# Performance work log

Measured on AMD Instinct MI355X. Metric: run time of the kernel, lower is better.

Reference implementation:

```python
"""Interleaved hybrid streaming-encoder trunk (chunk-causal, CHUNK = 64 frames).

Layer i uses token mixer (i mod 2): 0 -> S5 diagonal complex state-space layer,
1 -> RetNet multi-scale retention in its chunkwise-recurrent form. Every layer is
followed by a dense SwiGLU FFN. Pre-RMSNorm before every sub-layer, plain residual
adds, one final RMSNorm.

Inputs : x (BATCH, SEQ, D_MODEL) float32 plus per-layer parameters (stacked over
         the layers that use them).
Output : (BATCH, SEQ, D_MODEL).
"""
import math
import jax, jax.numpy as jnp
from jax import lax


D_MODEL = 1024
BATCH = 4
SEQ = 8192
DEPTH = 2

CHUNK = 64
N_MIXERS = 2
N_S5_LAYERS = (DEPTH + 1) // 2
N_RET_LAYERS = DEPTH // 2

S5_GROUP = 16
S5_GROUPS = D_MODEL // S5_GROUP
S5_STATE = 64
S5_DT_MIN = 1e-3
S5_DT_MAX = 1e-1

RET_QK_DIM = 256
RET_HEADS = D_MODEL // RET_QK_DIM
RET_V_DIM = 2 * RET_QK_DIM
RET_QK_WIDTH = RET_HEADS * RET_QK_DIM
RET_V_WIDTH = RET_HEADS * RET_V_DIM
RET_PROJ_WIDTH = 2 * RET_QK_WIDTH + 2 * RET_V_WIDTH
ROPE_BASE = 10000.0

FFN_HIDDEN = -(-8 * D_MODEL // (3 * 256)) * 256
NORM_EPS = 1e-6


def rmsnorm(x, g):
    xf = x.astype(jnp.float32)
    y = xf * lax.rsqrt(jnp.mean(jnp.square(xf), axis=-1, keepdims=True) + NORM_EPS)
    return (y * g.astype(jnp.float32)).astype(x.dtype)


def swiglu(u, w_gate, w_up, w_down):
    h = jax.nn.silu(u @ w_gate.astype(u.dtype)) * (u @ w_up.astype(u.dtype))
    return h @ w_down.astype(u.dtype)


def _linear_recurrence_combine(e1, e2):
    a1, b1 = e1
    a2, b2 = e2
    return a1 * a2, a2 * b1 + b2


def s5_mixer(u, lam_re, lam_im, log_step, b_re, b_im, c_re, c_im, d, glu_w, glu_b):
    f32 = jnp.float32
    bsz, seq, _ = u.shape
    uf = u.astype(f32).reshape(bsz, seq, S5_GROUPS, S5_GROUP)
    lam = lax.complex(lam_re.astype(f32), lam_im.astype(f32))
    step = jnp.exp(log_step.astype(f32))[:, None]
    lam_bar = jnp.exp(lam * step)
    b = lax.complex(b_re.astype(f32), b_im.astype(f32))
    b_bar = ((lam_bar - 1.0) / lam)[..., None] * b
    bu = jnp.einsum('blgn,gpn->blgp', uf.astype(jnp.complex64), b_bar)
    a = jnp.broadcast_to(lam_bar, (1, seq, S5_GROUPS, S5_STATE))
    _, states = lax.associative_scan(_linear_recurrence_combine, (a, bu), axis=1)
    c = lax.complex(c_re.astype(f32), c_im.astype(f32))
    y = jnp.einsum('gnp,blgp->blgn', c, states).real + d.astype(f32) * uf
    y = jax.nn.gelu(y.reshape(bsz, seq, D_MODEL))
    y = y * jax.nn.sigmoid(y @ glu_w.astype(f32) + glu_b.astype(f32))
    return y.astype(u.dtype)


def _rotary_tables(seq):
    inv_freq = 1.0 / (ROPE_BASE ** jnp.linspace(0.0, 1.0, RET_QK_DIM // 2, dtype=jnp.float32))
    ang = jnp.arange(seq, dtype=jnp.float32)[:, None] * inv_freq[None, :]
    return jnp.cos(ang)[None, :, None, :], jnp.sin(ang)[None, :, None, :]


def _apply_rotary(t, cos, sin):
    t1, t2 = jnp.split(t, 2, axis=-1)
    return jnp.concatenate([t1 * cos - t2 * sin, t1 * sin + t2 * cos], axis=-1)


def retention_mixer(u, w_qkvg, gn_w, w_o):
    f32 = jnp.float32
    bsz, seq, _ = u.shape
    n_chunks = seq // CHUNK
    proj = jnp.matmul(u, w_qkvg.astype(u.dtype)).astype(f32)
    q, k, v, g = jnp.split(proj, [RET_QK_WIDTH, 2 * RET_QK_WIDTH, 2 * RET_QK_WIDTH + RET_V_WIDTH], axis=-1)
    q = q.reshape(bsz, seq, RET_HEADS, RET_QK_DIM)
    k = k.reshape(bsz, seq, RET_HEADS, RET_QK_DIM) * (RET_QK_DIM ** -0.5)
    v = v.reshape(bsz, seq, RET_HEADS, RET_V_DIM)
    cos, sin = _rotary_tables(seq)
    q = _apply_rotary(q, cos, sin)
    k = _apply_rotary(k, cos, sin)

    log_gamma = jnp.log1p(-jnp.exp2(-5.0 - jnp.arange(RET_HEADS, dtype=f32)))
    pos = jnp.arange(CHUNK, dtype=f32)
    intra_decay = jnp.exp(log_gamma[:, None, None] * jnp.abs(pos[:, None] - pos[None, :]))
    q_decay = jnp.exp((pos[:, None] + 1.0) * log_gamma[None, :])
    k_decay = jnp.exp((CHUNK - 1.0 - pos)[:, None] * log_gamma[None, :])
    chunk_decay = jnp.exp(CHUNK * log_gamma)

    def to_chunks(t):
        return t.reshape(bsz, n_chunks, CHUNK, RET_HEADS, t.shape[-1]).swapaxes(0, 1)

    def step(state, qkv):
        qc, kc, vc = qkv
        scores = jnp.einsum('bihd,bjhd->bhij', qc, kc) * intra_decay
        o_intra = jnp.einsum('bhij,bjhe->bihe', scores, vc)
        o_cross = jnp.einsum('bihd,bhde->bihe', qc * q_decay[None, :, :, None], state)
        new_state = state * chunk_decay[None, :, None, None] + jnp.einsum(
            'bjhd,bjhe->bhde', kc * k_decay[None, :, :, None], vc)
        return new_state, o_intra + o_cross

    state0 = jnp.zeros((bsz, RET_HEADS, RET_QK_DIM, RET_V_DIM), f32)
    _, o = lax.scan(step, state0, (to_chunks(q), to_chunks(k), to_chunks(v)))
    o = o.swapaxes(0, 1).reshape(bsz, seq, RET_HEADS, RET_V_DIM)
    mean = jnp.mean(o, axis=-1, keepdims=True)
    var = jnp.mean(jnp.square(o - mean), axis=-1, keepdims=True)
    o = ((o - mean) * lax.rsqrt(var + NORM_EPS)).reshape(bsz, seq, RET_V_WIDTH) * gn_w.astype(f32)
    y = jax.nn.silu(g) * o
    return jnp.matmul(y.astype(u.dtype), w_o.astype(u.dtype))


def setup_inputs(seed: int = 0) -> dict:
    key = jax.random.key(seed)
    ks = jax.random.split(key, 24)
    f32 = jnp.float32
    nrm = lambda k, s, sc: jax.random.normal(k, s, f32) * sc
    x = jax.random.normal(ks[0], (BATCH, SEQ, D_MODEL), f32)

    s5_norm = 1.0 + nrm(ks[1], (N_S5_LAYERS, D_MODEL), 0.02)
    s5_lambda_re = -0.5 + nrm(ks[2], (N_S5_LAYERS, S5_GROUPS, S5_STATE), 0.01)
    s5_lambda_im = (math.pi * jnp.arange(S5_STATE, dtype=f32))[None, None, :] + nrm(
        ks[3], (N_S5_LAYERS, S5_GROUPS, S5_STATE), 0.01)
    s5_log_step = jax.random.uniform(ks[4], (N_S5_LAYERS, S5_GROUPS), f32,
                                     math.log(S5_DT_MIN), math.log(S5_DT_MAX))
    b_scale = (2.0 * S5_GROUP) ** -0.5
    s5_b_re = nrm(ks[5], (N_S5_LAYERS, S5_GROUPS, S5_STATE, S5_GROUP), b_scale)
    s5_b_im = nrm(ks[6], (N_S5_LAYERS, S5_GROUPS, S5_STATE, S5_GROUP), b_scale)
    c_scale = S5_STATE ** -0.5
    s5_c_re = nrm(ks[7], (N_S5_LAYERS, S5_GROUPS, S5_GROUP, S5_STATE), c_scale)
    s5_c_im = nrm(ks[8], (N_S5_LAYERS, S5_GROUPS, S5_GROUP, S5_STATE), c_scale)
    s5_d = nrm(ks[9], (N_S5_LAYERS, S5_GROUPS, S5_GROUP), 1.0)
    s5_glu_w = nrm(ks[10], (N_S5_LAYERS, D_MODEL, D_MODEL), D_MODEL ** -0.5)
    s5_glu_b = nrm(ks[11], (N_S5_LAYERS, D_MODEL), 0.01)

    ret_norm = 1.0 + nrm(ks[12], (N_RET_LAYERS, D_MODEL), 0.02)
    ret_w_qkvg = nrm(ks[13], (N_RET_LAYERS, D_MODEL, RET_PROJ_WIDTH), D_MODEL ** -0.5)
    ret_gn_w = 1.0 + nrm(ks[14], (N_RET_LAYERS, RET_V_WIDTH), 0.02)
    ret_w_o = nrm(ks[15], (N_RET_LAYERS, RET_V_WIDTH, D_MODEL), RET_V_WIDTH ** -0.5)

    ffn_norm = 1.0 + nrm(ks[16], (DEPTH, D_MODEL), 0.02)
    ffn_w_gate = nrm(ks[17], (DEPTH, D_MODEL, FFN_HIDDEN), D_MODEL ** -0.5)
    ffn_w_up = nrm(ks[18], (DEPTH, D_MODEL, FFN_HIDDEN), D_MODEL ** -0.5)
    ffn_w_down = nrm(ks[19], (DEPTH, FFN_HIDDEN, D_MODEL), FFN_HIDDEN ** -0.5)
    final_norm = 1.0 + nrm(ks[20], (D_MODEL,), 0.02)
    return {'x': x, 's5_norm': s5_norm, 's5_lambda_re': s5_lambda_re, 's5_lambda_im': s5_lambda_im,
            's5_log_step': s5_log_step, 's5_b_re': s5_b_re, 's5_b_im': s5_b_im,
            's5_c_re': s5_c_re, 's5_c_im': s5_c_im, 's5_d': s5_d,
            's5_glu_w': s5_glu_w, 's5_glu_b': s5_glu_b,
            'ret_norm': ret_norm, 'ret_w_qkvg': ret_w_qkvg, 'ret_gn_w': ret_gn_w, 'ret_w_o': ret_w_o,
            'ffn_norm': ffn_norm, 'ffn_w_gate': ffn_w_gate, 'ffn_w_up': ffn_w_up,
            'ffn_w_down': ffn_w_down, 'final_norm': final_norm}


def reference(x, s5_norm, s5_lambda_re, s5_lambda_im, s5_log_step, s5_b_re, s5_b_im,
              s5_c_re, s5_c_im, s5_d, s5_glu_w, s5_glu_b,
              ret_norm, ret_w_qkvg, ret_gn_w, ret_w_o,
              ffn_norm, ffn_w_gate, ffn_w_up, ffn_w_down, final_norm):
    for i in range(DEPTH):
        j = i // N_MIXERS
        if i % N_MIXERS == 0:
            x = x + s5_mixer(rmsnorm(x, s5_norm[j]), s5_lambda_re[j], s5_lambda_im[j],
                             s5_log_step[j], s5_b_re[j], s5_b_im[j], s5_c_re[j], s5_c_im[j],
                             s5_d[j], s5_glu_w[j], s5_glu_b[j])
        else:
            x = x + retention_mixer(rmsnorm(x, ret_norm[j]), ret_w_qkvg[j], ret_gn_w[j], ret_w_o[j])
        x = x + swiglu(rmsnorm(x, ffn_norm[i]), ffn_w_gate[i], ffn_w_up[i], ffn_w_down[i])
    return rmsnorm(x, final_norm)
```

## Files before the change

kernel.hip:

```cpp
#include <hip/hip_runtime.h>
#include <hip/hip_cooperative_groups.h>
#include <cstdio>
#include <cstdint>
#define MK_MODE 3
#define LAS __attribute__((address_space(3)))
#define GAS __attribute__((address_space(1)))
namespace mk {
typedef unsigned short bf16;
typedef short bf16x8 __attribute__((ext_vector_type(8)));
typedef short s16x4 __attribute__((ext_vector_type(4)));
typedef float f32x4 __attribute__((ext_vector_type(4)));
typedef unsigned u32x4 __attribute__((ext_vector_type(4)));
typedef unsigned u32x2 __attribute__((ext_vector_type(2)));
typedef __bf16 bf2_t __attribute__((ext_vector_type(2)));
typedef float f2_t __attribute__((ext_vector_type(2)));

constexpr int T = 32768, D = 1024, L = 8192, FF = 2816, PW = 6144, NWAVES = 8, NTHREADS = 512;
constexpr float EPS = 1e-6f;
constexpr float LOG2_ROPE = 13.287712379549449f;

constexpr size_t MiB = (size_t)1 << 20;
constexpr size_t WS_CTL = 0;
constexpr size_t WS_SSQ = 1 * MiB;
constexpr size_t WS_WGLU = 8 * MiB;
constexpr size_t WS_WGU0 = 10 * MiB, WS_WGU1 = 21 * MiB;
constexpr size_t WS_WDN0 = 32 * MiB, WS_WDN1 = 38 * MiB;
constexpr size_t WS_WQKVG = 44 * MiB;
constexpr size_t WS_WO = 56 * MiB;
constexpr size_t WS_XB = 64 * MiB;
constexpr size_t WS_PP = 64 * MiB;
constexpr size_t WS_U = 128 * MiB, WS_YG = 192 * MiB, WS_S5C = 256 * MiB;
constexpr size_t WS_H = 128 * MiB;
constexpr size_t WS_Q = 128 * MiB, WS_K = 192 * MiB, WS_VD = 256 * MiB, WS_SG = 384 * MiB;
constexpr size_t WS_END = 512 * MiB;
constexpr int S5C_TILES = 0, S5C_WIN = 16384, S5C_WOUT = 16384 + 65536, S5C_A16 = 16384 + 2 * 65536, S5C_STRIDE = S5C_A16 + 512;

constexpr int LDS_BYTES = 147456;

__device__ __forceinline__ unsigned pk2(float lo, float hi) { f2_t v = {lo, hi}; return __builtin_bit_cast(unsigned, __builtin_convertvector(v, bf2_t)); }
__device__ __forceinline__ float bf_lo(unsigned u) { return __uint_as_float(u << 16); }
__device__ __forceinline__ float bf_hi(unsigned u) { return __uint_as_float(u & 0xffff0000u); }
__device__ __forceinline__ float fast_sigmoid(float z) { return __builtin_amdgcn_rcpf(1.0f + __expf(-z)); }
__device__ __forceinline__ float fast_silu(float z) { return z * fast_sigmoid(z); }
__device__ __forceinline__ float log2_gamma(int h) { return log1pf(-exp2f(-5.0f - (float)h)) * 1.4426950408889634f; }
__device__ __forceinline__ void sincos_rev(float x, float& s, float& c) {
    const float hi = x * 0.15915494309189535f;
    const float lo = fmaf(x, 0.15915494309189535f, -hi) + x * 6.4206383e-9f;
    const float fr = (hi - rintf(hi)) + lo;
    s = __builtin_amdgcn_sinf(fr); c = __builtin_amdgcn_cosf(fr);
}
__device__ __forceinline__ float gelu_tanh(float y) {
    const float z = 0.7978845608028654f * (y + 0.044715f * y * y * y);
    const float e = __expf(2.0f * z);
    return 0.5f * y * (2.0f - 2.0f * __builtin_amdgcn_rcpf(e + 1.0f));
}
__device__ __forceinline__ float wave_sum(float v) {
#pragma unroll
    for (int o = 1; o < 64; o <<= 1) v += __shfl_xor(v, o);
    return v;
}
}
namespace mk {
typedef GAS unsigned gu32;
#define RLX_AGENT __ATOMIC_RELAXED, __HIP_MEMORY_SCOPE_AGENT
#define XB_TMO      128
#define XB_XCNT(j)  (256  + 64 * (j))
#define XB_XSUB(j)  (1280 + 64 * (j))
#define XB_XGEN(j)  (2304 + 64 * (j))
#define XB_TOP      3328
#define XB_TOPGEN   3392
#define XCD_BAR_WORDS 3456
#define XB_SPIN_CAP (1u << 18)

__device__ __forceinline__ unsigned xb_ld(unsigned* p)              { return __hip_atomic_load(p, __ATOMIC_RELAXED, __HIP_MEMORY_SCOPE_AGENT); }
__device__ __forceinline__ unsigned xb_add(unsigned* p, unsigned v) { return __hip_atomic_fetch_add(p, v, __ATOMIC_RELAXED, __HIP_MEMORY_SCOPE_AGENT); }
__device__ __forceinline__ unsigned xb_xcc_id() { return (unsigned)__builtin_amdgcn_s_getreg((3 << 11) | 20) & 0xFu; }
#define XB_SPIN(cond, bar) do { unsigned _sp = 0; while (cond) { __builtin_amdgcn_s_sleep(1); \
    if ((++_sp & 255u) == 0u) { if (xb_ld(&(bar)[XB_TMO])) break; if (_sp > XB_SPIN_CAP) { atomicAdd(&(bar)[XB_TMO], 1u); break; } } } } while (0)

struct XcdBarrier {
    unsigned* bar; unsigned x;
    volatile LAS unsigned* st;
};

__device__ __forceinline__ XcdBarrier xcd_barrier_post(unsigned* bar, volatile LAS unsigned* st) {
    XcdBarrier b; b.bar = bar; b.x = xb_xcc_id(); b.st = st;
    if (threadIdx.x == 0) (void)xb_add(&bar[XB_XCNT(b.x)], 1u);
    return b;
}
__device__ __forceinline__ void xcd_barrier_complete(unsigned* bar, unsigned x, unsigned& nloc, unsigned& nx) {
    const unsigned G = gridDim.x * gridDim.y * gridDim.z;
    unsigned sum, cnt, mine, sp = 0u;
    for (;;) {
        sum = 0u; cnt = 0u; mine = 0u;
#pragma unroll
        for (unsigned j = 0; j < 16; ++j) { const unsigned c = xb_ld(&bar[XB_XCNT(j)]); sum += c; cnt += (c > 0u) ? 1u : 0u; mine = (j == x) ? c : mine; }
        if (sum == G) break;
        __builtin_amdgcn_s_sleep(1);
        if ((++sp & 255u) == 0u) { if (xb_ld(&bar[XB_TMO])) break; if (sp > XB_SPIN_CAP) { atomicAdd(&bar[XB_TMO], 1u); break; } }
    }
    nloc = mine > 0u ? mine : 1u; nx = cnt > 0u ? cnt : 1u;
}

__device__ __forceinline__ void xcd_barrier(const XcdBarrier& b) {
    asm volatile("s_waitcnt vmcnt(0)" ::: "memory");
    __syncthreads();
    if (threadIdx.x == 0) {
        unsigned* bar = b.bar;
        __builtin_amdgcn_s_waitcnt(0);
        unsigned nloc = b.st[0], nx = b.st[1];
        if (nloc == 0u) { xcd_barrier_complete(bar, b.x, nloc, nx); b.st[0] = nloc; b.st[1] = nx; }
        const unsigned old = xb_add(&bar[XB_XSUB(b.x)], 1u);
        const unsigned gen = old / nloc;
        if (old + 1u == (gen + 1u) * nloc) {
            __builtin_amdgcn_fence(__ATOMIC_RELEASE, "agent");
            asm volatile("s_waitcnt vmcnt(0)" ::: "memory");
            const unsigned og = xb_add(&bar[XB_TOP], 1u);
            const unsigned tg = og / nx;
            if (og + 1u == (tg + 1u) * nx) xb_add(&bar[XB_TOPGEN], 1u);
            else XB_SPIN(xb_ld(&bar[XB_TOPGEN]) == tg, bar);
            __builtin_amdgcn_fence(__ATOMIC_ACQUIRE, "agent");
            xb_add(&bar[XB_XGEN(b.x)], 1u);
            asm volatile("s_waitcnt vmcnt(0)" ::: "memory");
        } else {
            XB_SPIN(xb_ld(&bar[XB_XGEN(b.x)]) == gen, bar);
            __builtin_amdgcn_fence(__ATOMIC_ACQUIRE, "agent");
            asm volatile("s_waitcnt vmcnt(0)" ::: "memory");
        }
    }
    __syncthreads();
}
}
namespace pg8 {
#define PG8_LAS __attribute__((address_space(3)))
typedef unsigned short bf16_t;
typedef short bf16x8 __attribute__((ext_vector_type(8)));
typedef float f32x4 __attribute__((ext_vector_type(4)));
typedef unsigned u32x4 __attribute__((ext_vector_type(4)));
constexpr int BM = 256, BK = 64, HALF = 128, HTB = HALF * BK * 2  , STAGE_BYTES = 8 * HTB, NXCD = 8, WGM = 8;

__host__ __device__ __forceinline__ int lds_byte(int r, int c) { const int st = (r >> 4) * 2 + (c >> 5), rr = r & 15, cc = c & 31, ob = rr * 64 + cc * 2; return st * 1024 + (ob ^ (((ob >> 9) & 1) << 5)); }
__host__ __device__ __forceinline__ void stage_rc(int b, int& R, int& C) { const int st = b / 1024, sb = b % 1024, swz = sb ^ (((sb >> 9) & 1) << 5); R = (st >> 1) * 16 + swz / 64; C = (st & 1) * 32 + (swz % 64) / 2; }
__host__ __device__ __forceinline__ int perm32(int rho) { const int n = rho >> 4, i = rho & 15; return 8 * (i >> 2) + 4 * n + (i & 3); }

struct Unit { int pm, pn; };
struct Gemm { const bf16_t* A; const bf16_t* Bt; int M, N, K; };

struct StaticOrder {
    int nM, nN, nwg, G, c;
    __host__ __device__ void init(int M, int N, int G_, int c_) { nM = M / BM; nN = N / BM; nwg = nM * nN; G = G_; c = c_; }
    __host__ __device__ bool next(int i, Unit& u) const {
        const long L = (long)i * G + c; if (L >= nwg) return false;
        int wgid = (int)L; { const int q = nwg / NXCD, r = nwg % NXCD, xcd = wgid % NXCD, off = wgid / NXCD; wgid = (xcd < r ? xcd * (q + 1) : r * (q + 1) + (xcd - r) * q) + off; }
        const int nig = WGM * nN, gid = wgid / nig, fm = gid * WGM, gsz = (nM - fm) < WGM ? (nM - fm) : WGM;
        u.pm = fm + ((wgid % nig) % gsz); u.pn = (wgid % nig) / gsz; return true;
    }
    __device__ __forceinline__ void a_ready(const Unit&) const {}
    __device__ __forceinline__ void done(const Unit&) const {}
};

__device__ __forceinline__ unsigned cvt_pk_bf16(float lo, float hi) { unsigned r; asm volatile("v_cvt_pk_bf16_f32 %0, %1, %2" : "=v"(r) : "v"(lo), "v"(hi)); return r; }
typedef float f32x2 __attribute__((ext_vector_type(2)));
template <class Epi, class Sched, bool ALIGN_EPI = false, bool SP2 = false>
__device__ __forceinline__ void gemm_phase(PG8_LAS unsigned char* lds, const Gemm g, const Sched& S, const Epi& E) {
    const int tid = threadIdx.x, wid = __builtin_amdgcn_readfirstlane(tid >> 6), lane = tid & 63, wr = wid >> 2, wc = wid & 3, fr = lane & 15, fq = lane >> 4;
    const int K = g.K, nt = K / BK;
    unsigned voffA[2], voffB[2];
#pragma unroll
    for (int i = 0; i < 2; ++i) { int R, C; stage_rc(tid * 16 + i * 8192, R, C); const int Rb = Epi::PERM ? ((R & ~31) + perm32(R & 31)) : R;
        voffA[i] = (unsigned)(R * K + C) * 2u; voffB[i] = (unsigned)(Rb * K + C) * 2u; }
    const size_t kstep = (size_t)(BK * 2);
    const size_t hstep = (size_t)HALF * K * 2;
    const size_t tstep = 2 * hstep;
    const unsigned ldsw = (unsigned)wid * 1024u;
    const int aoff = lds_byte(wr * 64 + fr, fq * 8), boff = lds_byte(wc * 32 + fr, fq * 8);
#define PG8_SA(b, h) (((b) * 2 + (h)) * HTB)
#define PG8_SB(b, h) ((4 + (b) * 2 + (h)) * HTB)
#define PG8_STAGE(bufoff, gbase, voff) do { _Pragma("unroll") for (int _i = 0; _i < 2; ++_i) \
        __builtin_amdgcn_global_load_lds((const unsigned*)((const char*)(gbase) + (voff)[_i]), (PG8_LAS unsigned*)(lds + (bufoff) + ldsw + _i * 8192), 16, 0, 0); } while (0)
#define PG8_LDA(dst, b, h) do { _Pragma("unroll") for (int m = 0; m < 4; ++m) _Pragma("unroll") for (int k = 0; k < 2; ++k) dst[m][k] = *(const PG8_LAS bf16x8*)(lds + PG8_SA(b, h) + aoff + m * 2048 + k * 1024); } while (0)
#define PG8_LDB(dst, b, h) do { _Pragma("unroll") for (int n = 0; n < 2; ++n) _Pragma("unroll") for (int k = 0; k < 2; ++k) dst[n][k] = *(const PG8_LAS bf16x8*)(lds + PG8_SB(b, h) + boff + n * 2048 + k * 1024); } while (0)
#define PG8_MMA(ai, bj, At, Bt) do { __builtin_amdgcn_s_setprio(1); _Pragma("unroll") for (int m = 0; m < 4; ++m) _Pragma("unroll") for (int n = 0; n < 2; ++n) _Pragma("unroll") for (int k = 0; k < 2; ++k) \
        acc[ai][bj][m][n] = __builtin_amdgcn_mfma_f32_16x16x32_bf16(Bt[n][k], At[m][k], acc[ai][bj][m][n], 0, 0, 0); __builtin_amdgcn_s_setprio(0); } while (0)
#define PG8_WAIT_V(n) asm volatile("s_waitcnt vmcnt(" #n ")" ::: "memory")
#define PG8_WAIT_L(n) asm volatile("s_waitcnt lgkmcnt(" #n ")" ::: "memory")
#define PG8_BAR __builtin_amdgcn_s_barrier()
#define PG8_SCHED __builtin_amdgcn_sched_barrier(0)
    Unit cur, nxt; int ui = 0;
    if (!S.next(0, cur)) return;
    f32x4 acc[2][2][4][2];
#pragma unroll
    for (int a = 0; a < 2; ++a)
#pragma unroll
        for (int b = 0; b < 2; ++b)
#pragma unroll
            for (int m = 0; m < 4; ++m)
#pragma unroll
                for (int n = 0; n < 2; ++n) acc[a][b][m][n] = (f32x4){0.f, 0.f, 0.f, 0.f};
    bf16x8 At[4][2], B0[2][2], B1[2][2];
    const char* cA = (const char*)g.A + (size_t)cur.pm * tstep; const char* cB = (const char*)g.Bt + (size_t)cur.pn * tstep;
    S.a_ready(cur);
    if constexpr (SP2) {
        PG8_STAGE(PG8_SB(0, 0), cB, voffB); PG8_STAGE(PG8_SB(0, 1), cB + hstep, voffB); PG8_STAGE(PG8_SA(0, 0), cA, voffA); PG8_STAGE(PG8_SA(0, 1), cA + hstep, voffA);
        if (wr == 1) PG8_BAR;
        PG8_WAIT_V(2); PG8_BAR;
        PG8_STAGE(PG8_SB(1, 0), cB + kstep, voffB); PG8_STAGE(PG8_SA(1, 0), cA + kstep, voffA); PG8_STAGE(PG8_SB(1, 1), cB + hstep + kstep, voffB);
        PG8_WAIT_V(6); PG8_BAR;
    } else {
        PG8_STAGE(PG8_SB(0, 0), cB, voffB); PG8_STAGE(PG8_SA(0, 0), cA, voffA); PG8_STAGE(PG8_SB(0, 1), cB + hstep, voffB); PG8_STAGE(PG8_SA(0, 1), cA + hstep, voffA);
        if (wr == 1) PG8_BAR;
        PG8_WAIT_V(4); PG8_BAR;
        PG8_STAGE(PG8_SB(1, 0), cB + kstep, voffB); PG8_STAGE(PG8_SA(1, 0), cA + kstep, voffA); PG8_STAGE(PG8_SB(1, 1), cB + hstep + kstep, voffB);
        PG8_WAIT_V(6); PG8_BAR;
    }
    for (;;) {
        const bool has_next = S.next(ui + 1, nxt);
        const char* nA = has_next ? (const char*)g.A + (size_t)nxt.pm * tstep : cA; const char* nB = has_next ? (const char*)g.Bt + (size_t)nxt.pn * tstep : cB;
        for (int t = 0; t < nt; t += 2) {
            const bool last = (t == nt - 2);
            const char* a1 = cA + (size_t)(t + 1) * kstep;
            const char* a2 = last ? nA : cA + (size_t)(t + 2) * kstep; const char* b2 = last ? nB : cB + (size_t)(t + 2) * kstep;
            const char* a3 = a2 + kstep; const char* b3 = b2 + kstep;
            if (last && has_next) S.a_ready(nxt);
            if constexpr (SP2) {
            PG8_LDB(B0, 0, 0); PG8_LDB(B1, 0, 1); PG8_SCHED; PG8_LDA(At, 0, 0); PG8_STAGE(PG8_SA(1, 1), a1 + hstep, voffA);
            PG8_WAIT_V(8); PG8_WAIT_L(0); PG8_BAR; PG8_MMA(0, 0, At, B0); PG8_MMA(0, 1, At, B1); PG8_BAR; PG8_SCHED;
            PG8_LDA(At, 0, 1); PG8_STAGE(PG8_SB(0, 0), b2, voffB); PG8_STAGE(PG8_SB(0, 1), b2 + hstep, voffB); PG8_STAGE(PG8_SA(0, 0), a2, voffA);
            PG8_WAIT_V(8); PG8_WAIT_L(0); PG8_BAR; PG8_MMA(1, 0, At, B0); PG8_MMA(1, 1, At, B1); PG8_BAR; PG8_SCHED;
            PG8_LDB(B0, 1, 0); PG8_LDB(B1, 1, 1); PG8_SCHED; PG8_LDA(At, 1, 0); PG8_STAGE(PG8_SA(0, 1), a2 + hstep, voffA);
            PG8_WAIT_V(8); PG8_WAIT_L(0); PG8_BAR; PG8_MMA(0, 0, At, B0); PG8_MMA(0, 1, At, B1); PG8_BAR; PG8_SCHED;
            PG8_LDA(At, 1, 1); PG8_STAGE(PG8_SB(1, 0), b3, voffB); PG8_STAGE(PG8_SB(1, 1), b3 + hstep, voffB); PG8_STAGE(PG8_SA(1, 0), a3, voffA);
            PG8_WAIT_V(8); PG8_WAIT_L(0); PG8_BAR; PG8_MMA(1, 0, At, B0); PG8_MMA(1, 1, At, B1); PG8_BAR; PG8_SCHED;
            } else {
            PG8_LDB(B0, 0, 0); PG8_SCHED; PG8_LDA(At, 0, 0); PG8_STAGE(PG8_SA(1, 1), a1 + hstep, voffA);
            PG8_WAIT_L(8); PG8_BAR; PG8_WAIT_L(0); PG8_MMA(0, 0, At, B0); PG8_BAR; PG8_SCHED;
            PG8_LDB(B1, 0, 1); PG8_STAGE(PG8_SB(0, 0), b2, voffB);
            PG8_BAR; PG8_WAIT_L(0); PG8_MMA(0, 1, At, B1); PG8_BAR;
            PG8_LDA(At, 0, 1); PG8_STAGE(PG8_SA(0, 0), a2, voffA);
            PG8_BAR; PG8_WAIT_L(0); PG8_MMA(1, 0, At, B0); PG8_BAR; PG8_SCHED;
            PG8_STAGE(PG8_SB(0, 1), b2 + hstep, voffB);
            PG8_WAIT_V(6); PG8_BAR; PG8_MMA(1, 1, At, B1); PG8_BAR;
            PG8_LDB(B0, 1, 0); PG8_SCHED; PG8_LDA(At, 1, 0); PG8_STAGE(PG8_SA(0, 1), a2 + hstep, voffA);
            PG8_WAIT_L(8); PG8_BAR; PG8_WAIT_L(0); PG8_MMA(0, 0, At, B0); PG8_BAR; PG8_SCHED;
            PG8_LDB(B1, 1, 1); PG8_STAGE(PG8_SB(1, 0), b3, voffB);
            PG8_BAR; PG8_WAIT_L(0); PG8_MMA(0, 1, At, B1); PG8_BAR;
            PG8_LDA(At, 1, 1); PG8_STAGE(PG8_SA(1, 0), a3, voffA);
            PG8_BAR; PG8_WAIT_L(0); PG8_MMA(1, 0, At, B0); PG8_BAR; PG8_SCHED;
            PG8_STAGE(PG8_SB(1, 1), b3 + hstep, voffB);
            PG8_WAIT_V(6); PG8_BAR; PG8_MMA(1, 1, At, B1); PG8_BAR;
            }
        }
        if constexpr (ALIGN_EPI) { if (wr == 0) PG8_BAR; }
        if constexpr (!Epi::AFTER_DRAIN) { E(acc, cur, wr, wc, fr, fq); S.done(cur); }
        if (!has_next) break;
#pragma unroll
        for (int a = 0; a < 2; ++a)
#pragma unroll
            for (int b = 0; b < 2; ++b)
#pragma unroll
                for (int m = 0; m < 4; ++m)
#pragma unroll
                    for (int n = 0; n < 2; ++n) acc[a][b][m][n] = (f32x4){0.f, 0.f, 0.f, 0.f};
        cur = nxt; cA = nA; cB = nB; ++ui;
        if constexpr (ALIGN_EPI) { if (wr == 1) PG8_BAR; }
    }
    PG8_WAIT_V(0);
    if constexpr (!ALIGN_EPI) { if (wr == 0) PG8_BAR; }
    PG8_BAR;
    if constexpr (Epi::AFTER_DRAIN) { E.fused(acc, cur, wr, wc, fr, fq, lds, wid, lane); S.done(cur); }
#undef PG8_SA
#undef PG8_SB
#undef PG8_STAGE
#undef PG8_LDA
#undef PG8_LDB
#undef PG8_MMA
#undef PG8_WAIT_V
#undef PG8_WAIT_L
#undef PG8_BAR
#undef PG8_SCHED
}
}
namespace pg8 {
using mk::pk2; using mk::bf_lo; using mk::bf_hi;
__device__ __forceinline__ float row_rstd(const float* part, int r, int fq) {
    const f32x4 v = *(const f32x4*)(part + (size_t)r * 16 + 4 * fq);
    float s = (v[0] + v[1]) + (v[2] + v[3]);
    s += __shfl_xor(s, 16); s += __shfl_xor(s, 32);
    return rsqrtf(s * (1.0f / 1024.0f) + mk::EPS);
}
template <bool GLU> struct EpiResid {
    static constexpr bool PERM = true, AFTER_DRAIN = false;
    const float* xin; float* xout; bf16_t* xb; float* part; const bf16_t* Yg; const float* bias;
    __device__ __forceinline__ void operator()(const f32x4 (&acc)[2][2][4][2], const Unit& u, int wr, int wc, int fr, int fq) const {
        const int row0 = u.pm * BM + wr * 64 + fr, colb = u.pn * BM + wc * 32 + 8 * fq;
#pragma unroll
        for (int ai = 0; ai < 2; ++ai)
#pragma unroll
            for (int m = 0; m < 4; ++m) {
                const int r = row0 + ai * HALF + m * 16; float ss = 0.f;
#pragma unroll
                for (int bj = 0; bj < 2; ++bj) {
                    const size_t off = (size_t)r * 1024 + colb + bj * HALF;
                    f32x4 v0 = acc[ai][bj][m][0], v1 = acc[ai][bj][m][1];
                    if (GLU) {
                        const f32x4 b0 = *(const f32x4*)(bias + colb + bj * HALF), b1 = *(const f32x4*)(bias + colb + bj * HALF + 4);
                        const u32x4 y = *(const u32x4*)(Yg + off);
                        v0[0] = bf_lo(y[0]) * mk::fast_sigmoid(v0[0] + b0[0]); v0[1] = bf_hi(y[0]) * mk::fast_sigmoid(v0[1] + b0[1]);
                        v0[2] = bf_lo(y[1]) * mk::fast_sigmoid(v0[2] + b0[2]); v0[3] = bf_hi(y[1]) * mk::fast_sigmoid(v0[3] + b0[3]);
                        v1[0] = bf_lo(y[2]) * mk::fast_sigmoid(v1[0] + b1[0]); v1[1] = bf_hi(y[2]) * mk::fast_sigmoid(v1[1] + b1[1]);
                        v1[2] = bf_lo(y[3]) * mk::fast_sigmoid(v1[2] + b1[2]); v1[3] = bf_hi(y[3]) * mk::fast_sigmoid(v1[3] + b1[3]);
                    }
                    const f32x4 o0 = *(const f32x4*)(xin + off) + v0, o1 = *(const f32x4*)(xin + off + 4) + v1;
                    *(f32x4*)(xout + off) = o0; *(f32x4*)(xout + off + 4) = o1;
                    u32x4 w; w.x = pk2(o0[0], o0[1]); w.y = pk2(o0[2], o0[3]); w.z = pk2(o1[0], o1[1]); w.w = pk2(o1[2], o1[3]);
                    *(u32x4*)(xb + off) = w;
                    ss += (o0[0] * o0[0] + o0[1] * o0[1]) + (o0[2] * o0[2] + o0[3] * o0[3]) + (o1[0] * o1[0] + o1[1] * o1[1]) + (o1[2] * o1[2] + o1[3] * o1[3]);
                }
                ss += __shfl_xor(ss, 16); ss += __shfl_xor(ss, 32);
                if (fq == 0) part[(size_t)r * 16 + u.pn * 4 + wc] = ss;
            }
    }
};
struct EpiGateUp {
    static constexpr bool PERM = true, AFTER_DRAIN = false;
    bf16_t* H; const float* part;
    __device__ __forceinline__ void operator()(const f32x4 (&acc)[2][2][4][2], const Unit& u, int wr, int wc, int fr, int fq) const {
        const int row0 = u.pm * BM + wr * 64 + fr, col = u.pn * HALF + wc * 32 + 8 * fq;
#pragma unroll
        for (int ai = 0; ai < 2; ++ai)
#pragma unroll
            for (int m = 0; m < 4; ++m) {
                const int r = row0 + ai * HALF + m * 16; const float rs = row_rstd(part, r, fq);
                float h[8];
#pragma unroll
                for (int n = 0; n < 2; ++n)
#pragma unroll
                    for (int j = 0; j < 4; ++j) h[4 * n + j] = mk::fast_silu(acc[ai][0][m][n][j] * rs) * (acc[ai][1][m][n][j] * rs);
                u32x4 w; w.x = pk2(h[0], h[1]); w.y = pk2(h[2], h[3]); w.z = pk2(h[4], h[5]); w.w = pk2(h[6], h[7]);
                *(u32x4*)(H + (size_t)r * mk::FF + col) = w;
            }
    }
};
struct EpiProj {
    static constexpr bool PERM = true, AFTER_DRAIN = false;
    bf16_t *Q, *K, *VD, *SG; const float* part;
    __device__ __forceinline__ void operator()(const f32x4 (&acc)[2][2][4][2], const Unit& u, int wr, int wc, int fr, int fq) const {
        const int row0 = u.pm * BM + wr * 64 + fr, cin = wc * 32 + 8 * fq;
        if (u.pn < 8) {
            const int h = u.pn & 3; bf16_t* dst = (u.pn < 4 ? Q : K) + h * 256 + cin; const float sc0 = u.pn < 4 ? 1.0f : 0.0625f;
            float invf[8];
#pragma unroll
            for (int j = 0; j < 8; ++j) invf[j] = exp2f(-((float)(cin + j) * (1.0f / 127.0f)) * mk::LOG2_ROPE);
#pragma unroll
            for (int ai = 0; ai < 2; ++ai)
#pragma unroll
                for (int m = 0; m < 4; ++m) {
                    const int r = row0 + ai * HALF + m * 16; const float sc = row_rstd(part, r, fq) * sc0, pos = (float)(r & (mk::L - 1));
                    float o1[8], o2[8];
#pragma unroll
                    for (int n = 0; n < 2; ++n)
#pragma unroll
                        for (int j = 0; j < 4; ++j) { float sn, cs; mk::sincos_rev(pos * invf[4 * n + j], sn, cs);
                            const float t1 = acc[ai][0][m][n][j] * sc, t2 = acc[ai][1][m][n][j] * sc;
                            o1[4 * n + j] = t1 * cs - t2 * sn; o2[4 * n + j] = t1 * sn + t2 * cs; }
                    u32x4 w1, w2; w1.x = pk2(o1[0], o1[1]); w1.y = pk2(o1[2], o1[3]); w1.z = pk2(o1[4], o1[5]); w1.w = pk2(o1[6], o1[7]);
                    w2.x = pk2(o2[0], o2[1]); w2.y = pk2(o2[2], o2[3]); w2.z = pk2(o2[4], o2[5]); w2.w = pk2(o2[6], o2[7]);
                    *(u32x4*)(dst + (size_t)r * 1024) = w1; *(u32x4*)(dst + (size_t)r * 1024 + 128) = w2;
                }
        } else {
            const bool isv = u.pn < 16; const int ct = isv ? u.pn - 8 : u.pn - 16;
            bf16_t* dst = (isv ? VD : SG) + ct * 256 + cin; const float lg = mk::log2_gamma(ct >> 1);
#pragma unroll
            for (int ai = 0; ai < 2; ++ai)
#pragma unroll
                for (int m = 0; m < 4; ++m) {
                    const int r = row0 + ai * HALF + m * 16; const float rs = row_rstd(part, r, fq);
                    const float vs = rs * exp2f(lg * (float)(63 - (r & 63)));
#pragma unroll
                    for (int bj = 0; bj < 2; ++bj) {
                        float o[8];
#pragma unroll
                        for (int n = 0; n < 2; ++n)
#pragma unroll
                            for (int j = 0; j < 4; ++j) { const float a = acc[ai][bj][m][n][j]; o[4 * n + j] = isv ? a * vs : mk::fast_silu(a * rs); }
                        u32x4 w; w.x = pk2(o[0], o[1]); w.y = pk2(o[2], o[3]); w.z = pk2(o[4], o[5]); w.w = pk2(o[6], o[7]);
                        *(u32x4*)(dst + (size_t)r * 2048 + bj * HALF) = w;
                    }
                }
        }
    }
};
}
namespace mk {
#define MFMA16(a, b, c) __builtin_amdgcn_mfma_f32_16x16x32_bf16((a), (b), (c), 0, 0, 0)
#define LDS_WAIT() asm volatile("s_waitcnt lgkmcnt(0)" ::: "memory")

struct Frame {
    LAS unsigned char* lds;
    int tid, lane, wave, G;
    const float* const* in; float* out; unsigned char* ws;
};

__device__ __forceinline__ void transpose_item(const float* W, int K, int N, const float* gain, bf16* WT, int mode, int item, LAS float* scr, int lane) {
    const int nblk = N / 32, kb = item / nblk, nb = item % nblk, k0 = 64 * kb, n0 = 32 * nb;
#pragma unroll 8
    for (int i = 0; i < 32; ++i) { const int kk = 2 * i + (lane >> 5); float v = W[(size_t)(k0 + kk) * N + n0 + (lane & 31)]; if (gain) v *= gain[k0 + kk]; scr[kk * 33 + (lane & 31)] = v; }
    LDS_WAIT(); asm volatile("" ::: "memory");
    const int c = lane & 7;
    const int r0 = (mode == 0) ? n0 : ((n0 >> 7) * 256 + (mode == 2 ? 128 : 0) + (n0 & 127));
#pragma unroll
    for (int j = 0; j < 4; ++j) { const int n = (lane >> 3) + 8 * j; const LAS float* s = scr + (8 * c) * 33 + n;
        u32x4 o; o.x = pk2(s[0 * 33], s[1 * 33]); o.y = pk2(s[2 * 33], s[3 * 33]); o.z = pk2(s[4 * 33], s[5 * 33]); o.w = pk2(s[6 * 33], s[7 * 33]);
        *(u32x4*)(WT + (size_t)(r0 + n) * K + k0 + 8 * c) = o; }
    LDS_WAIT(); asm volatile("" ::: "memory");
}
__device__ __forceinline__ void p0_weights(Frame& F) {
    LAS float* scr = (LAS float*)(F.lds + F.wave * 8448);
    const int gw = blockIdx.x * NWAVES + F.wave, NGW = F.G * NWAVES;
    constexpr int I_GLU = 16 * 32, I_GU = 16 * 88, I_DN = 44 * 32, I_QK = 16 * 192, I_WO = 32 * 32;
    constexpr int NITEMS = I_GLU + 2 * (2 * I_GU + I_DN) + I_QK + I_WO;
    unsigned char* ws = F.ws;
    for (int it = gw; it < NITEMS; it += NGW) {
        int r = it;
        if (r < I_GLU) { transpose_item(F.in[10], D, D, nullptr, (bf16*)(ws + WS_WGLU), 0, r, scr, F.lane); continue; } r -= I_GLU;
        bool done = false;
#pragma unroll
        for (int l = 0; l < 2; ++l) {
            if (done) break;
            bf16* gu = (bf16*)(ws + (l ? WS_WGU1 : WS_WGU0)); bf16* dn = (bf16*)(ws + (l ? WS_WDN1 : WS_WDN0));
            if (r < I_GU) { transpose_item(F.in[17] + (size_t)l * D * FF, D, FF, F.in[16] + l * D, gu, 1, r, scr, F.lane); done = true; break; } r -= I_GU;
            if (r < I_GU) { transpose_item(F.in[18] + (size_t)l * D * FF, D, FF, F.in[16] + l * D, gu, 2, r, scr, F.lane); done = true; break; } r -= I_GU;
            if (r < I_DN) { transpose_item(F.in[19] + (size_t)l * FF * D, FF, D, nullptr, dn, 0, r, scr, F.lane); done = true; break; } r -= I_DN;
        }
        if (done) continue;
        if (r < I_QK) { transpose_item(F.in[13], D, PW, F.in[12], (bf16*)(ws + WS_WQKVG), 0, r, scr, F.lane); continue; } r -= I_QK;
        transpose_item(F.in[15], 2048, D, nullptr, (bf16*)(ws + WS_WO), 0, r, scr, F.lane);
    }
}

__device__ __forceinline__ void p0_s5consts(Frame& F) {
    LAS float* ap = (LAS float*)(F.lds + 70000 - 70000 % 16);
    LAS float* bb = ap + 17 * 64 * 2;
    LAS float* cc = bb + 64 * 16 * 2;
    for (int item = blockIdx.x; item < 256; item += F.G) {
        const int g = item >> 2, part = item & 3, tid = F.tid;
        __syncthreads();
        if (tid < 64) {
            const int p = tid; const float lr = F.in[2][g * 64 + p], li = F.in[3][g * 64 + p], dt = expf(F.in[4][g]);
#pragma unroll 1
            for (int l = 0; l <= 16; ++l) { const float er = expf(lr * dt * (float)l); float sn, cs; sincos_rev(li * dt * (float)l, sn, cs); ap[(l * 64 + p) * 2] = er * cs; ap[(l * 64 + p) * 2 + 1] = er * sn; }
            const float er = expf(lr * dt); float sn, cs; sincos_rev(li * dt, sn, cs);
            const float ar = er * cs, ai = er * sn, nr = ar - 1.0f, ni = ai, den = lr * lr + li * li;
            const float fr = (nr * lr + ni * li) / den, fi = (ni * lr - nr * li) / den;
#pragma unroll 1
            for (int m = 0; m < 16; ++m) { const float br = F.in[5][(g * 64 + p) * 16 + m], bi = F.in[6][(g * 64 + p) * 16 + m]; bb[(p * 16 + m) * 2] = fr * br - fi * bi; bb[(p * 16 + m) * 2 + 1] = fr * bi + fi * br; }
        }
        for (int e = tid; e < 1024; e += NTHREADS) { cc[e * 2] = F.in[7][g * 1024 + e]; cc[e * 2 + 1] = F.in[8][g * 1024 + e]; }
        __syncthreads();
        unsigned char* sc = F.ws + WS_S5C + (size_t)g * S5C_STRIDE;
        bf16* tiles = (bf16*)(sc + S5C_TILES); bf16* win = (bf16*)(sc + S5C_WIN); bf16* wout = (bf16*)(sc + S5C_WOUT); float* a16 = (float*)(sc + S5C_A16);
        for (int e = tid; e < 1024; e += NTHREADS) {
            const int l = 4 * part + (e >> 8), n = (e >> 4) & 15, m = e & 15; float s = 0.f;
            for (int p = 0; p < 64; ++p) { const float ar = ap[(l * 64 + p) * 2], ai = ap[(l * 64 + p) * 2 + 1], br = bb[(p * 16 + m) * 2], bi = bb[(p * 16 + m) * 2 + 1];
                const float tr = ar * br - ai * bi, ti = ar * bi + ai * br; s += cc[(n * 64 + p) * 2] * tr - cc[(n * 64 + p) * 2 + 1] * ti; }
            if (l == 0 && n == m) s += F.in[9][g * 16 + n];
            const bf16 v = (bf16)(pk2(s, 0.f) & 0xffffu);
            tiles[(l * 16 + n) * 32 + m] = v;
            if (l + 1 <= 15) tiles[((l + 1) * 16 + n) * 32 + 16 + m] = v;
            if (l == 0) tiles[(0 * 16 + n) * 32 + 16 + m] = 0;
        }
        for (int e = tid; e < 8192; e += NTHREADS) {
            const int q = e >> 6, j = 4 * part + ((e >> 4) & 3), m = e & 15, p = q & 63, l = 15 - j;
            const float ar = ap[(l * 64 + p) * 2], ai = ap[(l * 64 + p) * 2 + 1], br = bb[(p * 16 + m) * 2], bi = bb[(p * 16 + m) * 2 + 1];
            const float v = q < 64 ? ar * br - ai * bi : ar * bi + ai * br;
            win[q * 256 + j * 16 + m] = (bf16)(pk2(v, 0.f) & 0xffffu);
        }
        for (int e = tid; e < 8192; e += NTHREADS) {
            const int i = 4 * part + (e >> 11), n = (e >> 7) & 15, q = e & 127, p = q & 63, l = i + 1;
            const float ar = ap[(l * 64 + p) * 2], ai = ap[(l * 64 + p) * 2 + 1], cr = cc[(n * 64 + p) * 2], ci = cc[(n * 64 + p) * 2 + 1];
            const float v = q < 64 ? cr * ar - ci * ai : -(cr * ai + ci * ar);
            wout[(i * 16 + n) * 128 + q] = (bf16)(pk2(v, 0.f) & 0xffffu);
        }
        if (part == 0 && tid < 64) { a16[tid * 2] = ap[(16 * 64 + tid) * 2]; a16[tid * 2 + 1] = ap[(16 * 64 + tid) * 2 + 1]; }
    }
}

template <int MODE> __device__ __forceinline__ void row_pass(Frame& F, const float* x, const float* g, void* dst, float* part) {
    const int gw = blockIdx.x * NWAVES + F.wave, NGW = F.G * NWAVES, lane = F.lane;
    for (int m = gw; m < T; m += NGW) {
        const f32x4* xr = (const f32x4*)(x + (size_t)m * D) + lane;
        f32x4 v[4]; float s = 0.f;
#pragma unroll
        for (int j = 0; j < 4; ++j) { v[j] = xr[64 * j]; s += (v[j][0] * v[j][0] + v[j][1] * v[j][1]) + (v[j][2] * v[j][2] + v[j][3] * v[j][3]); }
        s = wave_sum(s);
        const float rs = rsqrtf(s * (1.0f / D) + EPS);
        if (MODE == 2) {
            u32x2* o = (u32x2*)((bf16*)dst + (size_t)m * D) + lane;
#pragma unroll
            for (int j = 0; j < 4; ++j) { u32x2 w; w.x = pk2(v[j][0], v[j][1]); w.y = pk2(v[j][2], v[j][3]); o[64 * j] = w; }
            if (lane < 16) part[(size_t)m * 16 + lane] = lane == 0 ? s : 0.f;
        } else {
#pragma unroll
            for (int j = 0; j < 4; ++j) { const f32x4 gv = *((const f32x4*)g + lane + 64 * j); v[j] = v[j] * rs * gv; }
            if (MODE == 0) { u32x2* o = (u32x2*)((bf16*)dst + (size_t)m * D) + lane;
#pragma unroll
                for (int j = 0; j < 4; ++j) { u32x2 w; w.x = pk2(v[j][0], v[j][1]); w.y = pk2(v[j][2], v[j][3]); o[64 * j] = w; } }
            else { f32x4* o = (f32x4*)((float*)dst + (size_t)m * D) + lane;
#pragma unroll
                for (int j = 0; j < 4; ++j) o[64 * j] = v[j]; }
        }
    }
}

__device__ __forceinline__ void p1_s5(Frame& F) {
    constexpr int UBB = 16896, ZB_OFF = 2 * UBB, XS_OFF = ZB_OFF + 16896;
    const int tid = F.tid, w = F.wave, lane = F.lane, lr = lane & 15, lg = lane >> 4;
    for (int unit = blockIdx.x; unit < 256; unit += F.G) {
        const int xcd = unit & 7, slot = unit >> 3, g = 8 * xcd + (slot & 7), b = slot >> 3;
        const unsigned char* sc = F.ws + WS_S5C + (size_t)g * S5C_STRIDE;
        const bf16* tiles = (const bf16*)(sc + S5C_TILES); const bf16* win = (const bf16*)(sc + S5C_WIN); const bf16* wout = (const bf16*)(sc + S5C_WOUT); const float* a16 = (const float*)(sc + S5C_A16);
        const bf16* Ub = (const bf16*)(F.ws + WS_U) + (size_t)b * L * D + g * 16;
        bf16* Yb = (bf16*)(F.ws + WS_YG) + (size_t)b * L * D + g * 16;
        const int ilo = w, ihi = 15 - w;
        bf16x8 WinF[8], WoF[2][4], Tlo[4], Thi[8];
#pragma unroll
        for (int ks = 0; ks < 8; ++ks) WinF[ks] = *(const bf16x8*)(win + (16 * w + lr) * 256 + 32 * ks + 8 * lg);
#pragma unroll
        for (int ks = 0; ks < 4; ++ks) { WoF[0][ks] = *(const bf16x8*)(wout + (ilo * 16 + lr) * 128 + 32 * ks + 8 * lg); WoF[1][ks] = *(const bf16x8*)(wout + (ihi * 16 + lr) * 128 + 32 * ks + 8 * lg); }
#pragma unroll
        for (int jp = 0; jp < 4; ++jp) { const int e = ilo - 2 * jp; Tlo[jp] = *(const bf16x8*)(tiles + ((e < 0 ? 0 : e) * 16 + lr) * 32 + 8 * lg); }
#pragma unroll
        for (int jp = 0; jp < 8; ++jp) { const int e = ihi - 2 * jp; Thi[jp] = *(const bf16x8*)(tiles + ((e < 0 ? 0 : e) * 16 + lr) * 32 + 8 * lg); }
        const float a16r = a16[(lane) * 2], a16i = a16[(lane) * 2 + 1];
        float xr = 0.f, xi = 0.f;
        u32x4 ur0, ur1;
        { const bf16* up = Ub + (size_t)tid * D; ur0 = *(const u32x4*)up; ur1 = *(const u32x4*)(up + 8); }
        { LAS unsigned char* ub = F.lds + (tid >> 4) * 528 + (tid & 15) * 32; *(LAS u32x4*)ub = ur0; *(LAS u32x4*)(ub + 16) = ur1; }
        __syncthreads();
#pragma unroll 1
        for (int s = 0; s < 16; ++s) {
            LAS unsigned char* UBc = F.lds + (s & 1) * UBB; LAS unsigned char* UBn = F.lds + ((s + 1) & 1) * UBB;
            if (s + 1 < 16) { const bf16* up = Ub + (size_t)((s + 1) * 512 + tid) * D; ur0 = *(const u32x4*)up; ur1 = *(const u32x4*)(up + 8); }
            {
                f32x4 z0 = {0.f, 0.f, 0.f, 0.f}, z1 = z0;
#pragma unroll
                for (int ks = 0; ks < 8; ++ks) {
                    const LAS unsigned char* a = UBc + lr * 528 + (2 * ks + (lg >> 1)) * 32 + (lg & 1) * 16;
                    const bf16x8 u0 = *(const LAS bf16x8*)a, u1 = *(const LAS bf16x8*)(a + 16 * 528);
                    z0 = MFMA16(WinF[ks], u0, z0); z1 = MFMA16(WinF[ks], u1, z1);
                }
                LAS unsigned char* zb = F.lds + ZB_OFF + lr * 528 + (16 * w + 4 * lg) * 4;
                *(LAS f32x4*)zb = z0; *(LAS f32x4*)(zb + 16 * 528) = z1;
            }
            __syncthreads();
            if (w == 0) {
                const LAS float* zf = (const LAS float*)(F.lds + ZB_OFF); LAS bf16* xs = (LAS bf16*)(F.lds + XS_OFF);
#pragma unroll
                for (int hc = 0; hc < 2; ++hc) {
                    float zr[16], zi[16];
#pragma unroll
                    for (int c = 0; c < 16; ++c) { zr[c] = zf[(16 * hc + c) * 132 + lane]; zi[c] = zf[(16 * hc + c) * 132 + 64 + lane]; }
#pragma unroll
                    for (int c = 0; c < 16; ++c) {
                        const unsigned pk = pk2(xr, xi);
                        xs[(16 * hc + c) * 136 + lane] = (bf16)(pk & 0xffffu); xs[(16 * hc + c) * 136 + 64 + lane] = (bf16)(pk >> 16);
                        const float nr = a16r * xr - a16i * xi + zr[c], ni = a16r * xi + a16i * xr + zi[c]; xr = nr; xi = ni;
                    }
                }
            }
            if (s + 1 < 16) { LAS unsigned char* ub = UBn + (tid >> 4) * 528 + (tid & 15) * 32; *(LAS u32x4*)ub = ur0; *(LAS u32x4*)(ub + 16) = ur1; }
            __syncthreads();
#pragma unroll
            for (int ii = 0; ii < 2; ++ii) {
                const int i = ii ? ihi : ilo;
                f32x4 a0 = {0.f, 0.f, 0.f, 0.f}, a1 = a0;
#pragma unroll
                for (int jp = 0; jp < (ii ? 8 : 4); ++jp) {
                    if (jp <= (i >> 1)) {
                        const LAS unsigned char* a = UBc + lr * 528 + (2 * jp + (lg >> 1)) * 32 + (lg & 1) * 16;
                        const bf16x8 u0 = *(const LAS bf16x8*)a, u1 = *(const LAS bf16x8*)(a + 16 * 528);
                        const bf16x8 tt = ii ? Thi[jp] : Tlo[jp];
                        a0 = MFMA16(tt, u0, a0); a1 = MFMA16(tt, u1, a1);
                    }
                }
#pragma unroll
                for (int ks = 0; ks < 4; ++ks) {
                    const LAS unsigned char* a = F.lds + XS_OFF + lr * 272 + (32 * ks + 8 * lg) * 2;
                    const bf16x8 x0 = *(const LAS bf16x8*)a, x1 = *(const LAS bf16x8*)(a + 16 * 272);
                    a0 = MFMA16(WoF[ii][ks], x0, a0); a1 = MFMA16(WoF[ii][ks], x1, a1);
                }
                { u32x2 o; o.x = pk2(gelu_tanh(a0[0]), gelu_tanh(a0[1])); o.y = pk2(gelu_tanh(a0[2]), gelu_tanh(a0[3]));
                  *(u32x2*)(Yb + (size_t)(s * 512 + lr * 16 + i) * D + 4 * lg) = o; }
                { u32x2 o; o.x = pk2(gelu_tanh(a1[0]), gelu_tanh(a1[1])); o.y = pk2(gelu_tanh(a1[2]), gelu_tanh(a1[3]));
                  *(u32x2*)(Yb + (size_t)(s * 512 + (16 + lr) * 16 + i) * D + 4 * lg) = o; }
            }
        }
        __syncthreads();
    }
}

__device__ __forceinline__ void p6_scores(Frame& F) {
    const int w = F.wave, lane = F.lane, lr = lane & 15, lg = lane >> 4, it = w & 3, jh = w >> 2;
    const bf16* Q = (const bf16*)(F.ws + WS_Q); const bf16* K = (const bf16*)(F.ws + WS_K); bf16* PP = (bf16*)(F.ws + WS_PP);
    for (int unit = blockIdx.x; unit < 2048; unit += F.G) {
        const int c = unit & 127, bh = unit >> 7, b = bh >> 2, h = bh & 3; const float lg2 = log2_gamma(h);
        const size_t tokbase = (size_t)b * L + c * 64;
        bf16x8 qf[8];
#pragma unroll
        for (int ks = 0; ks < 8; ++ks) qf[ks] = *(const bf16x8*)(Q + (tokbase + 16 * it + lr) * 1024 + 256 * h + 32 * ks + 8 * lg);
#pragma unroll
        for (int jt = 0; jt < 2; ++jt) {
            f32x4 acc = {0.f, 0.f, 0.f, 0.f};
#pragma unroll
            for (int ks = 0; ks < 8; ++ks) { const bf16x8 kf = *(const bf16x8*)(K + (tokbase + 32 * jh + 16 * jt + lr) * 1024 + 256 * h + 32 * ks + 8 * lg); acc = MFMA16(kf, qf[ks], acc); }
            const int i = 16 * it + lr, j0 = 32 * jh + 16 * jt + 4 * lg; float o[4];
#pragma unroll
            for (int r = 0; r < 4; ++r) { const int j = j0 + r; const int ex = (j <= i) ? -64 : 2 * (j - i) - 64; o[r] = acc[r] * exp2f(lg2 * (float)ex); }
            u32x2 wv; wv.x = pk2(o[0], o[1]); wv.y = pk2(o[2], o[3]);
            *(u32x2*)(PP + (size_t)unit * 4096 + i * 64 + j0) = wv;
        }
    }
}

#define TR8(d0, d1, d2, d3, d4, d5, d6, d7, addr, o0, o1, o2, o3, o4, o5, o6, o7) \
    asm volatile("ds_read_b64_tr_b16 %0, %8 offset:%9\n\tds_read_b64_tr_b16 %1, %8 offset:%10\n\tds_read_b64_tr_b16 %2, %8 offset:%11\n\tds_read_b64_tr_b16 %3, %8 offset:%12\n\t" \
                 "ds_read_b64_tr_b16 %4, %8 offset:%13\n\tds_read_b64_tr_b16 %5, %8 offset:%14\n\tds_read_b64_tr_b16 %6, %8 offset:%15\n\tds_read_b64_tr_b16 %7, %8 offset:%16\n\ts_waitcnt lgkmcnt(0)" \
                 : "=&v"(d0), "=&v"(d1), "=&v"(d2), "=&v"(d3), "=&v"(d4), "=&v"(d5), "=&v"(d6), "=&v"(d7) \
                 : "v"(addr), "i"(o0), "i"(o1), "i"(o2), "i"(o3), "i"(o4), "i"(o5), "i"(o6), "i"(o7) : "memory")
#define TR4(d0, d1, d2, d3, addr, o0, o1, o2, o3) \
    asm volatile("ds_read_b64_tr_b16 %0, %4 offset:%5\n\tds_read_b64_tr_b16 %1, %4 offset:%6\n\tds_read_b64_tr_b16 %2, %4 offset:%7\n\tds_read_b64_tr_b16 %3, %4 offset:%8\n\ts_waitcnt lgkmcnt(0)" \
                 : "=&v"(d0), "=&v"(d1), "=&v"(d2), "=&v"(d3) : "v"(addr), "i"(o0), "i"(o1), "i"(o2), "i"(o3) : "memory")
__device__ __forceinline__ bf16x8 cat8(s16x4 lo, s16x4 hi) { return (bf16x8){lo[0], lo[1], lo[2], lo[3], hi[0], hi[1], hi[2], hi[3]}; }

__device__ __forceinline__ void p7_ret(Frame& F, bool probe) {
    constexpr int SBB = 16896, KBB = 33792, VBB = 5120, SB_OFF = 0, KB_OFF = 2 * SBB, VB_OFF = KB_OFF + 2 * KBB;
    const int tid = F.tid, w = F.wave, lane = F.lane, lr = lane & 15, lg = lane >> 4, it = w & 3, eh = w >> 2, dq = w & 3, q_ = lr >> 2, p_ = lr & 3;
    for (int unit = blockIdx.x; unit < 256; unit += F.G) {
        const int xcd = unit & 7, slot = unit >> 3, bh = 2 * xcd + (slot >> 4), es = slot & 15, b = bh >> 2, h = bh & 3;
        const float lg2 = log2_gamma(h), cd = exp2f(64.0f * lg2), rowscale = exp2f((float)(16 * it + lr + 1) * lg2);
        const bf16* Qp = (const bf16*)(F.ws + WS_Q) + (size_t)b * L * 1024 + 256 * h + (size_t)(16 * it + lr) * 1024 + 8 * lg;
        const bf16* Kp = (const bf16*)(F.ws + WS_K) + (size_t)b * L * 1024 + 256 * h;
        bf16* Vp = (bf16*)(F.ws + WS_VD) + (size_t)b * L * 2048 + h * 512 + es * 32;
        const bf16* Pp = (const bf16*)(F.ws + WS_PP) + (size_t)bh * 128 * 4096 + (16 * it + lr) * 64 + 8 * lg;
        f32x4 S[4];
#pragma unroll
        for (int mt = 0; mt < 4; ++mt) S[mt] = (f32x4){0.f, 0.f, 0.f, 0.f};
        u32x4 kr[4], vr = {0u, 0u, 0u, 0u}; bf16x8 qf[8], pf[2];
#define P7_LOAD(c_) do { \
            _Pragma("unroll") for (int i_ = 0; i_ < 4; ++i_) { const int id_ = tid + 512 * i_; kr[i_] = *(const u32x4*)(Kp + (size_t)((c_) * 64 + (id_ >> 5)) * 1024 + 8 * (id_ & 31)); } \
            if (tid < 256) vr = *(const u32x4*)(Vp + (size_t)((c_) * 64 + (tid >> 2)) * 2048 + 8 * (tid & 3)); \
            _Pragma("unroll") for (int ks_ = 0; ks_ < 8; ++ks_) qf[ks_] = *(const bf16x8*)(Qp + (size_t)(c_) * 64 * 1024 + 32 * ks_); \
            _Pragma("unroll") for (int ks_ = 0; ks_ < 2; ++ks_) pf[ks_] = *(const bf16x8*)(Pp + (size_t)(c_) * 4096 + 32 * ks_); } while (0)
        P7_LOAD(0);
#pragma unroll 1
        for (int c = 0; c < 128; ++c) {
            LAS unsigned char* SBc = F.lds + SB_OFF + (c & 1) * SBB; LAS unsigned char* KBc = F.lds + KB_OFF + (c & 1) * KBB; LAS unsigned char* VBc = F.lds + VB_OFF + (c & 1) * VBB;
#pragma unroll
            for (int mt = 0; mt < 4; ++mt) { u32x2 wv; wv.x = pk2(S[mt][0], S[mt][1]); wv.y = pk2(S[mt][2], S[mt][3]); *(LAS u32x2*)(SBc + (16 * eh + lr) * 528 + (64 * dq + 16 * mt + 4 * lg) * 2) = wv; }
#pragma unroll
            for (int i = 0; i < 4; ++i) { const int id = tid + 512 * i; *(LAS u32x4*)(KBc + (id >> 5) * 528 + (id & 31) * 16) = kr[i]; }
            if (tid < 256) *(LAS u32x4*)(VBc + (tid >> 2) * 80 + (tid & 3) * 16) = vr;
            bf16x8 qc[8], pc[2];
#pragma unroll
            for (int ks = 0; ks < 8; ++ks) qc[ks] = qf[ks];
            pc[0] = pf[0]; pc[1] = pf[1];
            if (c + 1 < 128) P7_LOAD(c + 1);
            __syncthreads();
            f32x4 ao = {0.f, 0.f, 0.f, 0.f};
#pragma unroll
            for (int ks = 0; ks < 8; ++ks) { const bf16x8 sf = *(const LAS bf16x8*)(SBc + (16 * eh + lr) * 528 + (32 * ks + 8 * lg) * 2); ao = MFMA16(sf, qc[ks], ao); }
            s16x4 v0, v1, v2, v3;
            { const unsigned va = (unsigned)(uintptr_t)(VBc + (8 * lg + q_) * 80 + (16 * eh + 4 * p_) * 2);
              TR4(v0, v1, v2, v3, va, 0, 4 * 80, 32 * 80, 36 * 80); }
            const bf16x8 vT0 = cat8(v0, v1), vT1 = cat8(v2, v3);
            ao = MFMA16(vT0, pc[0], ao); ao = MFMA16(vT1, pc[1], ao);
            { u32x2 wv; wv.x = pk2(ao[0] * rowscale, ao[1] * rowscale); wv.y = pk2(ao[2] * rowscale, ao[3] * rowscale);
              if (!probe) *(u32x2*)(Vp + (size_t)(c * 64 + 16 * it + lr) * 2048 + 16 * eh + 4 * lg) = wv; else asm volatile("" :: "v"(wv.x), "v"(wv.y)); }
            const unsigned ka = (unsigned)(uintptr_t)(KBc + (8 * lg + q_) * 528 + (64 * dq + 4 * p_) * 2);
#pragma unroll
            for (int ks2 = 0; ks2 < 2; ++ks2) {
                s16x4 k0, k1, k2, k3, k4, k5, k6, k7;
                if (ks2 == 0) TR8(k0, k1, k2, k3, k4, k5, k6, k7, ka, 0, 4 * 528, 32, 4 * 528 + 32, 64, 4 * 528 + 64, 96, 4 * 528 + 96);
                else TR8(k0, k1, k2, k3, k4, k5, k6, k7, ka, 32 * 528, 36 * 528, 32 * 528 + 32, 36 * 528 + 32, 32 * 528 + 64, 36 * 528 + 64, 32 * 528 + 96, 36 * 528 + 96);
                const bf16x8 vt = ks2 ? vT1 : vT0;
                if (ks2 == 0) {
#pragma unroll
                    for (int mt = 0; mt < 4; ++mt) S[mt] = S[mt] * cd;
                }
                S[0] = MFMA16(cat8(k0, k1), vt, S[0]); S[1] = MFMA16(cat8(k2, k3), vt, S[1]); S[2] = MFMA16(cat8(k4, k5), vt, S[2]); S[3] = MFMA16(cat8(k6, k7), vt, S[3]);
            }
        }
#undef P7_LOAD
        __syncthreads();
    }
}

__device__ __forceinline__ void p8_gn(Frame& F, bool probe) {
    const int gw = blockIdx.x * NWAVES + F.wave, NGW = F.G * NWAVES, lane = F.lane;
    const bf16* O = (const bf16*)(F.ws + WS_VD); bf16* SG = (bf16*)(F.ws + WS_SG); const float* gnw = F.in[14];
    for (int item = gw; item < T * 4; item += NGW) {
        const size_t off = (size_t)item * 512 + 8 * lane; const int hcol = (item & 3) * 512 + 8 * lane;
        const u32x4 ov = *(const u32x4*)(O + off), gv = *(const u32x4*)(SG + off);
        float o[8] = {bf_lo(ov.x), bf_hi(ov.x), bf_lo(ov.y), bf_hi(ov.y), bf_lo(ov.z), bf_hi(ov.z), bf_lo(ov.w), bf_hi(ov.w)};
        float sg[8] = {bf_lo(gv.x), bf_hi(gv.x), bf_lo(gv.y), bf_hi(gv.y), bf_lo(gv.z), bf_hi(gv.z), bf_lo(gv.w), bf_hi(gv.w)};
        float s = 0.f;
#pragma unroll
        for (int j = 0; j < 8; ++j) s += o[j];
        const float mean = wave_sum(s) * (1.0f / 512.0f); float q = 0.f;
#pragma unroll
        for (int j = 0; j < 8; ++j) { o[j] -= mean; q += o[j] * o[j]; }
        const float rs = rsqrtf(wave_sum(q) * (1.0f / 512.0f) + EPS);
        const f32x4 w0 = *(const f32x4*)(gnw + hcol), w1 = *(const f32x4*)(gnw + hcol + 4);
        float y[8];
#pragma unroll
        for (int j = 0; j < 8; ++j) y[j] = sg[j] * o[j] * rs * (j < 4 ? w0[j] : w1[j - 4]);
        u32x4 wv; wv.x = pk2(y[0], y[1]); wv.y = pk2(y[2], y[3]); wv.z = pk2(y[4], y[5]); wv.w = pk2(y[6], y[7]);
        if (!probe) *(u32x4*)(SG + off) = wv; else asm volatile("" :: "v"(wv.x), "v"(wv.y), "v"(wv.z), "v"(wv.w));
    }
}
}
namespace mk {
namespace cg = cooperative_groups;
enum { PH_PREP = 0, PH_S5 = 1, PH_GLU = 2, PH_GU0 = 3, PH_DN0 = 4, PH_PROJ = 5, PH_SCORE = 6, PH_REC = 7, PH_GN = 8, PH_WO = 9, PH_GU1 = 10, PH_DN1 = 11, PH_FINAL = 12, PH_ADAPT = 13 };
struct Args { const float* in[21]; float* out; unsigned char* ws; unsigned mask; unsigned flags; };

__global__ void __launch_bounds__(NTHREADS, 2) mk_fwd(Args a) {
    extern __shared__ __attribute__((aligned(16))) unsigned char lds_raw[];
    cg::grid_group grid = cg::this_grid();
    Frame F;
    F.lds = (LAS unsigned char*)lds_raw; F.tid = threadIdx.x; F.lane = F.tid & 63; F.wave = __builtin_amdgcn_readfirstlane(F.tid >> 6); F.G = gridDim.x;
    F.in = a.in; F.out = a.out; F.ws = a.ws;
    unsigned char* ws = a.ws; const unsigned mask = a.mask; const bool probe = (a.flags & 1u) != 0u;
    float* RX = probe ? (float*)(ws + 304 * MiB) : a.out; bf16* RXB = probe ? (bf16*)(ws + 432 * MiB) : (bf16*)(ws + WS_XB); float* RSSQ = probe ? (float*)(ws + 496 * MiB) : (float*)(ws + WS_SSQ);
    volatile LAS unsigned* MISC = (volatile LAS unsigned*)(F.lds + LDS_BYTES - 256);
    if (F.tid < 64) MISC[F.tid] = 0u;
    __syncthreads();
    XcdBarrier bar = xcd_barrier_post((unsigned*)(ws + WS_CTL) + 1024, MISC + 8);
    bool dirty = false; int nseam = 0;
#define SEAM() do { if (dirty) { if (nseam == 0) grid.sync(); else xcd_barrier(bar); ++nseam; } dirty = true; } while (0)
#define ON(p) (mask & (1u << (p)))
    bf16* XB = (bf16*)(ws + WS_XB); float* SSQ = (float*)(ws + WS_SSQ);
    typedef pg8::StaticOrder SO;

    if (ON(PH_PREP) || ON(PH_ADAPT)) {
        SEAM();
        if (ON(PH_ADAPT)) row_pass<2>(F, F.out, nullptr, XB, SSQ);
        if (ON(PH_PREP)) { p0_weights(F); p0_s5consts(F); row_pass<0>(F, a.in[0], a.in[1], ws + WS_U, nullptr); }
    }
    if (ON(PH_S5)) { SEAM(); p1_s5(F); }
    if (ON(PH_GLU)) { SEAM();
        pg8::Gemm g{(const bf16*)(ws + WS_YG), (const bf16*)(ws + WS_WGLU), T, D, D}; SO S; S.init(T, D, F.G, (int)blockIdx.x);
        pg8::EpiResid<true> E{a.in[0], RX, RXB, RSSQ, (const bf16*)(ws + WS_YG), a.in[11]};
        pg8::gemm_phase<pg8::EpiResid<true>, SO, true, true>(F.lds, g, S, E); }
#define FFN_PHASES(l) do { \
        if (ON(l ? PH_GU1 : PH_GU0)) { SEAM(); \
            pg8::Gemm g{XB, (const bf16*)(ws + (l ? WS_WGU1 : WS_WGU0)), T, 2 * FF, D}; SO S; S.init(T, 2 * FF, F.G, (int)blockIdx.x); \
            pg8::EpiGateUp E{(bf16*)(ws + WS_H), SSQ}; \
            pg8::gemm_phase<pg8::EpiGateUp, SO, true, true>(F.lds, g, S, E); } \
        if (ON(l ? PH_DN1 : PH_DN0)) { SEAM(); \
            pg8::Gemm g{(const bf16*)(ws + WS_H), (const bf16*)(ws + (l ? WS_WDN1 : WS_WDN0)), T, D, FF}; SO S; S.init(T, D, F.G, (int)blockIdx.x); \
            pg8::EpiResid<false> E{a.out, RX, RXB, RSSQ, nullptr, nullptr}; \
            pg8::gemm_phase<pg8::EpiResid<false>, SO, true, true>(F.lds, g, S, E); } } while (0)
    FFN_PHASES(0);
    if (ON(PH_PROJ)) { SEAM();
        pg8::Gemm g{XB, (const bf16*)(ws + WS_WQKVG), T, PW, D}; SO S; S.init(T, PW, F.G, (int)blockIdx.x);
        pg8::EpiProj E{(bf16*)(ws + WS_Q), (bf16*)(ws + WS_K), (bf16*)(ws + WS_VD), (bf16*)(ws + WS_SG), SSQ};
        pg8::gemm_phase<pg8::EpiProj, SO, true, true>(F.lds, g, S, E); }
    if (ON(PH_SCORE)) { SEAM(); p6_scores(F); }
    if (ON(PH_REC)) { SEAM(); p7_ret(F, probe); }
    if (ON(PH_GN)) { SEAM(); p8_gn(F, probe); }
    if (ON(PH_WO)) { SEAM();
        pg8::Gemm g{(const bf16*)(ws + WS_SG), (const bf16*)(ws + WS_WO), T, D, 2048}; SO S; S.init(T, D, F.G, (int)blockIdx.x);
        pg8::EpiResid<false> E{a.out, RX, RXB, RSSQ, nullptr, nullptr};
        pg8::gemm_phase<pg8::EpiResid<false>, SO, true, true>(F.lds, g, S, E); }
    FFN_PHASES(1);
#undef FFN_PHASES
    if (ON(PH_FINAL)) { SEAM(); row_pass<1>(F, a.out, a.in[20], RX, nullptr); }
#undef SEAM
#undef ON
}

static int g_grid = 0;
inline void launch(void* const* d_in, void* d_out, void* d_ws, unsigned mask, hipStream_t stream, unsigned flags = 0) {
    if (g_grid == 0) {
        int dev = 0, cus = 0, per_cu = 0;
        hipGetDevice(&dev); hipDeviceGetAttribute(&cus, hipDeviceAttributeMultiprocessorCount, dev);
        hipFuncSetAttribute((const void*)mk_fwd, hipFuncAttributeMaxDynamicSharedMemorySize, LDS_BYTES);
        hipOccupancyMaxActiveBlocksPerMultiprocessor(&per_cu, (const void*)mk_fwd, NTHREADS, LDS_BYTES);
        if (per_cu < 1) { fprintf(stderr, "mk_fwd: occupancy query says %d blocks per CU\n", per_cu); per_cu = 1; }
        g_grid = cus;
        (void)hipGetLastError();
    }
    (void)hipMemsetAsync(d_ws, 0, 65536, stream);
    Args a{};
    for (int i = 0; i < 21; ++i) a.in[i] = (const float*)d_in[i];
    a.out = (float*)d_out; a.ws = (unsigned char*)d_ws; a.mask = mask; a.flags = flags;
    void* args[] = {&a};
    hipError_t e = hipLaunchCooperativeKernel((const void*)mk_fwd, dim3(g_grid), dim3(NTHREADS), args, LDS_BYTES, stream);
    if (e != hipSuccess) fprintf(stderr, "mk_fwd: cooperative launch failed: %s (grid %d)\n", hipGetErrorString(e), g_grid);
}
}
#ifndef MK_MODE
#define MK_MODE 1
#endif
#define BIT(p) (1u << (mk::p))
extern "C" void kernel_launch(void* const* d_in, const int* in_sizes, int n_in, void* d_out, int out_size, void* d_ws, size_t ws_size, hipStream_t stream) {
    const float* x = (const float*)d_in[0]; float* out = (float*)d_out; char* ws = (char*)d_ws;
#if MK_MODE == 1
    nv::s5_sublayer(d_in, x, out, ws, stream);
    mk::launch(d_in, d_out, d_ws, BIT(PH_ADAPT) | BIT(PH_PREP) | BIT(PH_GU0) | BIT(PH_DN0), stream);
    nv::ret_sublayer(d_in, out, ws, stream);
    mk::launch(d_in, d_out, d_ws, BIT(PH_ADAPT) | BIT(PH_PREP) | BIT(PH_GU1) | BIT(PH_DN1) | BIT(PH_FINAL), stream);
#elif MK_MODE == 2
    mk::launch(d_in, d_out, d_ws, BIT(PH_PREP) | BIT(PH_S5) | BIT(PH_GLU) | BIT(PH_GU0) | BIT(PH_DN0), stream);
    nv::ret_sublayer(d_in, out, ws, stream);
    mk::launch(d_in, d_out, d_ws, BIT(PH_ADAPT) | BIT(PH_PREP) | BIT(PH_GU1) | BIT(PH_DN1) | BIT(PH_FINAL), stream);
#else
    mk::launch(d_in, d_out, d_ws, 0x1fffu, stream);
#ifdef PROBE_MASK
    for (int r = 0; r < PROBE_REP; ++r) mk::launch(d_in, d_out, d_ws, PROBE_MASK, stream, 1u);
#endif
#endif
}
```

Baseline: 2.660 ms.

## Carry residual stream in bf16 only, split retention recurrence by d-half, vectorize transposes

The fp32 residual copy is no longer written or re-read in the residual epilogues. Later layers rebuild the residual from the bf16 mirror, and the final RMSNorm reads bf16 instead of fp32. This cuts global memory traffic but stores the residual stream at bf16 precision, which adds rounding error across layers. The retention recurrence now splits the q/k dimension across the two wave halves, combines partial outputs through LDS, and ping-pongs two register sets to prefetch two chunks ahead. The weight-transpose loads are vectorized to f32x4, and the score scratch buffer moves into the output buffer.

```diff
diff --git a/kernel.hip b/kernel.hip
--- a/kernel.hip
+++ b/kernel.hip
@@ -28,7 +28,6 @@
 constexpr size_t WS_WQKVG = 44 * MiB;
 constexpr size_t WS_WO = 56 * MiB;
 constexpr size_t WS_XB = 64 * MiB;
-constexpr size_t WS_PP = 64 * MiB;
 constexpr size_t WS_U = 128 * MiB, WS_YG = 192 * MiB, WS_S5C = 256 * MiB;
 constexpr size_t WS_H = 128 * MiB;
 constexpr size_t WS_Q = 128 * MiB, WS_K = 192 * MiB, WS_VD = 256 * MiB, WS_SG = 384 * MiB;
@@ -290,7 +289,7 @@
 }
 template <bool GLU> struct EpiResid {
     static constexpr bool PERM = true, AFTER_DRAIN = false;
-    const float* xin; float* xout; bf16_t* xb; float* part; const bf16_t* Yg; const float* bias;
+    const float* xin; bf16_t* xb; float* part; const bf16_t* Yg; const float* bias;
     __device__ __forceinline__ void operator()(const f32x4 (&acc)[2][2][4][2], const Unit& u, int wr, int wc, int fr, int fq) const {
         const int row0 = u.pm * BM + wr * 64 + fr, colb = u.pn * BM + wc * 32 + 8 * fq;
 #pragma unroll
@@ -301,7 +300,7 @@
 #pragma unroll
                 for (int bj = 0; bj < 2; ++bj) {
                     const size_t off = (size_t)r * 1024 + colb + bj * HALF;
-                    f32x4 v0 = acc[ai][bj][m][0], v1 = acc[ai][bj][m][1];
+                    f32x4 v0 = acc[ai][bj][m][0], v1 = acc[ai][bj][m][1], x0, x1;
                     if (GLU) {
                         const f32x4 b0 = *(const f32x4*)(bias + colb + bj * HALF), b1 = *(const f32x4*)(bias + colb + bj * HALF + 4);
                         const u32x4 y = *(const u32x4*)(Yg + off);
@@ -309,9 +308,12 @@
                         v0[2] = bf_lo(y[1]) * mk::fast_sigmoid(v0[2] + b0[2]); v0[3] = bf_hi(y[1]) * mk::fast_sigmoid(v0[3] + b0[3]);
                         v1[0] = bf_lo(y[2]) * mk::fast_sigmoid(v1[0] + b1[0]); v1[1] = bf_hi(y[2]) * mk::fast_sigmoid(v1[1] + b1[1]);
                         v1[2] = bf_lo(y[3]) * mk::fast_sigmoid(v1[2] + b1[2]); v1[3] = bf_hi(y[3]) * mk::fast_sigmoid(v1[3] + b1[3]);
+                        x0 = *(const f32x4*)(xin + off); x1 = *(const f32x4*)(xin + off + 4);
+                    } else {
+                        const u32x4 xv = *(const u32x4*)(xb + off);
+                        x0 = (f32x4){bf_lo(xv[0]), bf_hi(xv[0]), bf_lo(xv[1]), bf_hi(xv[1])}; x1 = (f32x4){bf_lo(xv[2]), bf_hi(xv[2]), bf_lo(xv[3]), bf_hi(xv[3])};
                     }
-                    const f32x4 o0 = *(const f32x4*)(xin + off) + v0, o1 = *(const f32x4*)(xin + off + 4) + v1;
-                    *(f32x4*)(xout + off) = o0; *(f32x4*)(xout + off + 4) = o1;
+                    const f32x4 o0 = x0 + v0, o1 = x1 + v1;
                     u32x4 w; w.x = pk2(o0[0], o0[1]); w.y = pk2(o0[2], o0[3]); w.z = pk2(o1[0], o1[1]); w.w = pk2(o1[2], o1[3]);
                     *(u32x4*)(xb + off) = w;
                     ss += (o0[0] * o0[0] + o0[1] * o0[1]) + (o0[2] * o0[2] + o0[3] * o0[3]) + (o1[0] * o1[0] + o1[1] * o1[1]) + (o1[2] * o1[2] + o1[3] * o1[3]);
@@ -399,12 +401,17 @@
     LAS unsigned char* lds;
     int tid, lane, wave, G;
     const float* const* in; float* out; unsigned char* ws;
+    bf16* pp;
 };
 
 __device__ __forceinline__ void transpose_item(const float* W, int K, int N, const float* gain, bf16* WT, int mode, int item, LAS float* scr, int lane) {
     const int nblk = N / 32, kb = item / nblk, nb = item % nblk, k0 = 64 * kb, n0 = 32 * nb;
-#pragma unroll 8
-    for (int i = 0; i < 32; ++i) { const int kk = 2 * i + (lane >> 5); float v = W[(size_t)(k0 + kk) * N + n0 + (lane & 31)]; if (gain) v *= gain[k0 + kk]; scr[kk * 33 + (lane & 31)] = v; }
+    f32x4 v[8];
+#pragma unroll
+    for (int i = 0; i < 8; ++i) v[i] = *(const f32x4*)(W + (size_t)(k0 + (lane >> 3) + 8 * i) * N + n0 + 4 * (lane & 7));
+#pragma unroll
+    for (int i = 0; i < 8; ++i) { const int kk = (lane >> 3) + 8 * i; const float gs = gain ? gain[k0 + kk] : 1.0f; LAS float* d = scr + kk * 33 + 4 * (lane & 7);
+        d[0] = v[i][0] * gs; d[1] = v[i][1] * gs; d[2] = v[i][2] * gs; d[3] = v[i][3] * gs; }
     LDS_WAIT(); asm volatile("" ::: "memory");
     const int c = lane & 7;
     const int r0 = (mode == 0) ? n0 : ((n0 >> 7) * 256 + (mode == 2 ? 128 : 0) + (n0 & 127));
@@ -485,7 +492,7 @@
     }
 }
 
-template <int MODE> __device__ __forceinline__ void row_pass(Frame& F, const float* x, const float* g, void* dst, float* part) {
+__device__ __forceinline__ void rows_to_u(Frame& F, const float* x, const float* g, bf16* dst) {
     const int gw = blockIdx.x * NWAVES + F.wave, NGW = F.G * NWAVES, lane = F.lane;
     for (int m = gw; m < T; m += NGW) {
         const f32x4* xr = (const f32x4*)(x + (size_t)m * D) + lane;
@@ -494,21 +501,29 @@
         for (int j = 0; j < 4; ++j) { v[j] = xr[64 * j]; s += (v[j][0] * v[j][0] + v[j][1] * v[j][1]) + (v[j][2] * v[j][2] + v[j][3] * v[j][3]); }
         s = wave_sum(s);
         const float rs = rsqrtf(s * (1.0f / D) + EPS);
-        if (MODE == 2) {
-            u32x2* o = (u32x2*)((bf16*)dst + (size_t)m * D) + lane;
-#pragma unroll
-            for (int j = 0; j < 4; ++j) { u32x2 w; w.x = pk2(v[j][0], v[j][1]); w.y = pk2(v[j][2], v[j][3]); o[64 * j] = w; }
-            if (lane < 16) part[(size_t)m * 16 + lane] = lane == 0 ? s : 0.f;
-        } else {
-#pragma unroll
-            for (int j = 0; j < 4; ++j) { const f32x4 gv = *((const f32x4*)g + lane + 64 * j); v[j] = v[j] * rs * gv; }
-            if (MODE == 0) { u32x2* o = (u32x2*)((bf16*)dst + (size_t)m * D) + lane;
-#pragma unroll
-                for (int j = 0; j < 4; ++j) { u32x2 w; w.x = pk2(v[j][0], v[j][1]); w.y = pk2(v[j][2], v[j][3]); o[64 * j] = w; } }
-            else { f32x4* o = (f32x4*)((float*)dst + (size_t)m * D) + lane;
-#pragma unroll
-                for (int j = 0; j < 4; ++j) o[64 * j] = v[j]; }
-        }
+        u32x2* o = (u32x2*)(dst + (size_t)m * D) + lane;
+#pragma unroll
+        for (int j = 0; j < 4; ++j) { const f32x4 gv = *((const f32x4*)g + lane + 64 * j); const f32x4 y = v[j] * rs * gv; u32x2 w; w.x = pk2(y[0], y[1]); w.y = pk2(y[2], y[3]); o[64 * j] = w; }
+    }
+}
+__device__ __forceinline__ void rows_final(Frame& F, const bf16* xb, const float* g, float* dst) {
+    const int gw = blockIdx.x * NWAVES + F.wave, NGW = F.G * NWAVES, lane = F.lane;
+    for (int m = gw; m < T; m += NGW) {
+        const u32x4* xr = (const u32x4*)(xb + (size_t)m * D) + lane;
+        float v[2][8]; float s = 0.f;
+#pragma unroll
+        for (int j = 0; j < 2; ++j) { const u32x4 u = xr[64 * j];
+            v[j][0] = bf_lo(u.x); v[j][1] = bf_hi(u.x); v[j][2] = bf_lo(u.y); v[j][3] = bf_hi(u.y); v[j][4] = bf_lo(u.z); v[j][5] = bf_hi(u.z); v[j][6] = bf_lo(u.w); v[j][7] = bf_hi(u.w);
+#pragma unroll
+            for (int e = 0; e < 8; ++e) s += v[j][e] * v[j][e]; }
+        s = wave_sum(s);
+        const float rs = rsqrtf(s * (1.0f / D) + EPS);
+#pragma unroll
+        for (int j = 0; j < 2; ++j) { const f32x4 g0 = *(const f32x4*)(g + 8 * lane + 512 * j), g1 = *(const f32x4*)(g + 8 * lane + 512 * j + 4);
+            f32x4 o0, o1;
+#pragma unroll
+            for (int e = 0; e < 4; ++e) { o0[e] = v[j][e] * rs * g0[e]; o1[e] = v[j][4 + e] * rs * g1[e]; }
+            float* op = dst + (size_t)m * D + 8 * lane + 512 * j; *(f32x4*)op = o0; *(f32x4*)(op + 4) = o1; }
     }
 }
 
@@ -601,7 +616,7 @@
 
 __device__ __forceinline__ void p6_scores(Frame& F) {
     const int w = F.wave, lane = F.lane, lr = lane & 15, lg = lane >> 4, it = w & 3, jh = w >> 2;
-    const bf16* Q = (const bf16*)(F.ws + WS_Q); const bf16* K = (const bf16*)(F.ws + WS_K); bf16* PP = (bf16*)(F.ws + WS_PP);
+    const bf16* Q = (const bf16*)(F.ws + WS_Q); const bf16* K = (const bf16*)(F.ws + WS_K); bf16* PP = F.pp;
     for (int unit = blockIdx.x; unit < 2048; unit += F.G) {
         const int c = unit & 127, bh = unit >> 7, b = bh >> 2, h = bh & 3; const float lg2 = log2_gamma(h);
         const size_t tokbase = (size_t)b * L + c * 64;
@@ -627,73 +642,96 @@
                  "ds_read_b64_tr_b16 %4, %8 offset:%13\n\tds_read_b64_tr_b16 %5, %8 offset:%14\n\tds_read_b64_tr_b16 %6, %8 offset:%15\n\tds_read_b64_tr_b16 %7, %8 offset:%16\n\ts_waitcnt lgkmcnt(0)" \
                  : "=&v"(d0), "=&v"(d1), "=&v"(d2), "=&v"(d3), "=&v"(d4), "=&v"(d5), "=&v"(d6), "=&v"(d7) \
                  : "v"(addr), "i"(o0), "i"(o1), "i"(o2), "i"(o3), "i"(o4), "i"(o5), "i"(o6), "i"(o7) : "memory")
-#define TR4(d0, d1, d2, d3, addr, o0, o1, o2, o3) \
-    asm volatile("ds_read_b64_tr_b16 %0, %4 offset:%5\n\tds_read_b64_tr_b16 %1, %4 offset:%6\n\tds_read_b64_tr_b16 %2, %4 offset:%7\n\tds_read_b64_tr_b16 %3, %4 offset:%8\n\ts_waitcnt lgkmcnt(0)" \
-                 : "=&v"(d0), "=&v"(d1), "=&v"(d2), "=&v"(d3) : "v"(addr), "i"(o0), "i"(o1), "i"(o2), "i"(o3) : "memory")
 __device__ __forceinline__ bf16x8 cat8(s16x4 lo, s16x4 hi) { return (bf16x8){lo[0], lo[1], lo[2], lo[3], hi[0], hi[1], hi[2], hi[3]}; }
 
+struct P7Regs { u32x4 kr[4]; u32x4 vr; bf16x8 qf[4]; bf16x8 pf; };
+struct P7Ctx { const bf16 *Kp, *Qp, *Pp; bf16* Vp; int tid; };
+__device__ __forceinline__ void p7_load_kv(const P7Ctx& C, P7Regs& R, int c) {
+#pragma unroll
+    for (int i = 0; i < 4; ++i) { const int id = C.tid + 512 * i; R.kr[i] = *(const u32x4*)(C.Kp + (size_t)(c * 64 + (id >> 5)) * 1024 + 8 * (id & 31)); }
+    if (C.tid < 256) R.vr = *(const u32x4*)(C.Vp + (size_t)(c * 64 + (C.tid >> 2)) * 2048 + 8 * (C.tid & 3));
+}
+__device__ __forceinline__ void p7_load_qp(const P7Ctx& C, P7Regs& R, int c) {
+#pragma unroll
+    for (int ks = 0; ks < 4; ++ks) R.qf[ks] = *(const bf16x8*)(C.Qp + (size_t)c * 64 * 1024 + 32 * ks);
+    R.pf = *(const bf16x8*)(C.Pp + (size_t)c * 4096);
+}
+
 __device__ __forceinline__ void p7_ret(Frame& F, bool probe) {
-    constexpr int SBB = 16896, KBB = 33792, VBB = 5120, SB_OFF = 0, KB_OFF = 2 * SBB, VB_OFF = KB_OFF + 2 * KBB;
-    const int tid = F.tid, w = F.wave, lane = F.lane, lr = lane & 15, lg = lane >> 4, it = w & 3, eh = w >> 2, dq = w & 3, q_ = lr >> 2, p_ = lr & 3;
+    constexpr int SBB = 16896, KBB = 33792, VBB = 5120, OBB = 8192, SB_OFF = 0, KB_OFF = 2 * SBB, VB_OFF = KB_OFF + 2 * KBB, OB_OFF = VB_OFF + 2 * VBB;
+    const int tid = F.tid, w = F.wave, lane = F.lane, lr = lane & 15, lg = lane >> 4, it = w & 3, dh = w >> 2, dq = w & 3, q_ = lr >> 2, p_ = lr & 3;
     for (int unit = blockIdx.x; unit < 256; unit += F.G) {
         const int xcd = unit & 7, slot = unit >> 3, bh = 2 * xcd + (slot >> 4), es = slot & 15, b = bh >> 2, h = bh & 3;
         const float lg2 = log2_gamma(h), cd = exp2f(64.0f * lg2), rowscale = exp2f((float)(16 * it + lr + 1) * lg2);
-        const bf16* Qp = (const bf16*)(F.ws + WS_Q) + (size_t)b * L * 1024 + 256 * h + (size_t)(16 * it + lr) * 1024 + 8 * lg;
-        const bf16* Kp = (const bf16*)(F.ws + WS_K) + (size_t)b * L * 1024 + 256 * h;
-        bf16* Vp = (bf16*)(F.ws + WS_VD) + (size_t)b * L * 2048 + h * 512 + es * 32;
-        const bf16* Pp = (const bf16*)(F.ws + WS_PP) + (size_t)bh * 128 * 4096 + (16 * it + lr) * 64 + 8 * lg;
+        P7Ctx C;
+        C.tid = tid;
+        C.Qp = (const bf16*)(F.ws + WS_Q) + (size_t)b * L * 1024 + 256 * h + (size_t)(16 * it + lr) * 1024 + 128 * dh + 8 * lg;
+        C.Kp = (const bf16*)(F.ws + WS_K) + (size_t)b * L * 1024 + 256 * h;
+        C.Vp = (bf16*)(F.ws + WS_VD) + (size_t)b * L * 2048 + h * 512 + es * 32;
+        C.Pp = (const bf16*)F.pp + (size_t)bh * 128 * 4096 + (16 * it + lr) * 64 + 32 * dh + 8 * lg;
         f32x4 S[4];
 #pragma unroll
         for (int mt = 0; mt < 4; ++mt) S[mt] = (f32x4){0.f, 0.f, 0.f, 0.f};
-        u32x4 kr[4], vr = {0u, 0u, 0u, 0u}; bf16x8 qf[8], pf[2];
-#define P7_LOAD(c_) do { \
-            _Pragma("unroll") for (int i_ = 0; i_ < 4; ++i_) { const int id_ = tid + 512 * i_; kr[i_] = *(const u32x4*)(Kp + (size_t)((c_) * 64 + (id_ >> 5)) * 1024 + 8 * (id_ & 31)); } \
-            if (tid < 256) vr = *(const u32x4*)(Vp + (size_t)((c_) * 64 + (tid >> 2)) * 2048 + 8 * (tid & 3)); \
-            _Pragma("unroll") for (int ks_ = 0; ks_ < 8; ++ks_) qf[ks_] = *(const bf16x8*)(Qp + (size_t)(c_) * 64 * 1024 + 32 * ks_); \
-            _Pragma("unroll") for (int ks_ = 0; ks_ < 2; ++ks_) pf[ks_] = *(const bf16x8*)(Pp + (size_t)(c_) * 4096 + 32 * ks_); } while (0)
-        P7_LOAD(0);
+        f32x4 ap0 = {0.f, 0.f, 0.f, 0.f}, ap1 = ap0;
+        P7Regs RA, RB; RA.vr = (u32x4){0u, 0u, 0u, 0u}; RB.vr = RA.vr;
+        p7_load_kv(C, RA, 0); p7_load_qp(C, RA, 0); p7_load_kv(C, RB, 1); p7_load_qp(C, RB, 1);
+#define P7_STEP(c, R) do { \
+            LAS unsigned char* SBc = F.lds + SB_OFF + ((c) & 1) * SBB; LAS unsigned char* KBc = F.lds + KB_OFF + ((c) & 1) * KBB; \
+            LAS unsigned char* VBc = F.lds + VB_OFF + ((c) & 1) * VBB; LAS unsigned char* OBc = F.lds + OB_OFF + ((c) & 1) * OBB; LAS unsigned char* OBp = F.lds + OB_OFF + (((c) + 1) & 1) * OBB; \
+            _Pragma("unroll") for (int mt = 0; mt < 4; ++mt) { u32x2 wv; wv.x = pk2(S[mt][0], S[mt][1]); wv.y = pk2(S[mt][2], S[mt][3]); *(LAS u32x2*)(SBc + (16 * dh + lr) * 528 + (64 * dq + 16 * mt + 4 * lg) * 2) = wv; } \
+            _Pragma("unroll") for (int i = 0; i < 4; ++i) { const int id = tid + 512 * i; *(LAS u32x4*)(KBc + (id >> 5) * 528 + (id & 31) * 16) = R.kr[i]; } \
+            if (tid < 256) *(LAS u32x4*)(VBc + (tid >> 2) * 80 + (tid & 3) * 16) = R.vr; \
+            if ((c) + 2 < 128) p7_load_kv(C, R, (c) + 2); \
+            __syncthreads(); \
+              \
+            if (dh == 0 && (c) > 0) { \
+                const f32x4 b0 = *(const LAS f32x4*)(OBp + ((it * 2 + 0) * 64 + lane) * 16), b1 = *(const LAS f32x4*)(OBp + ((it * 2 + 1) * 64 + lane) * 16); \
+                const f32x4 o0 = (ap0 + b0) * rowscale, o1 = (ap1 + b1) * rowscale; \
+                u32x2 w0, w1; w0.x = pk2(o0[0], o0[1]); w0.y = pk2(o0[2], o0[3]); w1.x = pk2(o1[0], o1[1]); w1.y = pk2(o1[2], o1[3]); \
+                bf16* op = C.Vp + (size_t)(((c) - 1) * 64 + 16 * it + lr) * 2048 + 4 * lg; \
+                if (!probe) { *(u32x2*)op = w0; *(u32x2*)(op + 16) = w1; } else asm volatile("" :: "v"(w0.x), "v"(w0.y), "v"(w1.x), "v"(w1.y)); \
+            } \
+              \
+            s16x4 v0, v1, v2, v3, v4, v5, v6, v7; \
+            { const unsigned va = (unsigned)(uintptr_t)(VBc + (8 * lg + q_) * 80 + (4 * p_) * 2); \
+              TR8(v0, v1, v2, v3, v4, v5, v6, v7, va, 0, 4 * 80, 32, 4 * 80 + 32, 32 * 80, 36 * 80, 32 * 80 + 32, 36 * 80 + 32); } \
+            const bf16x8 vt00 = cat8(v0, v1), vt10 = cat8(v2, v3), vt01 = cat8(v4, v5), vt11 = cat8(v6, v7);     \
+              \
+            f32x4 a0 = {0.f, 0.f, 0.f, 0.f}, a1 = a0; \
+            _Pragma("unroll") for (int ks = 0; ks < 4; ++ks) { \
+                const bf16x8 s0 = *(const LAS bf16x8*)(SBc + lr * 528 + (128 * dh + 32 * ks + 8 * lg) * 2), s1 = *(const LAS bf16x8*)(SBc + (16 + lr) * 528 + (128 * dh + 32 * ks + 8 * lg) * 2); \
+                a0 = MFMA16(s0, R.qf[ks], a0); a1 = MFMA16(s1, R.qf[ks], a1); } \
+            a0 = MFMA16(dh ? vt01 : vt00, R.pf, a0); a1 = MFMA16(dh ? vt11 : vt10, R.pf, a1); \
+            if ((c) + 2 < 128) p7_load_qp(C, R, (c) + 2); \
+            if (dh == 1) { *(LAS f32x4*)(OBc + ((it * 2 + 0) * 64 + lane) * 16) = a0; *(LAS f32x4*)(OBc + ((it * 2 + 1) * 64 + lane) * 16) = a1; } else { ap0 = a0; ap1 = a1; } \
+              \
+            const unsigned ka = (unsigned)(uintptr_t)(KBc + (8 * lg + q_) * 528 + (64 * dq + 4 * p_) * 2); \
+            { s16x4 k0, k1, k2, k3, k4, k5, k6, k7; \
+              TR8(k0, k1, k2, k3, k4, k5, k6, k7, ka, 0, 4 * 528, 32, 4 * 528 + 32, 64, 4 * 528 + 64, 96, 4 * 528 + 96); \
+              const bf16x8 vt = dh ? vt10 : vt00; \
+              _Pragma("unroll") for (int mt = 0; mt < 4; ++mt) S[mt] = S[mt] * cd; \
+              S[0] = MFMA16(cat8(k0, k1), vt, S[0]); S[1] = MFMA16(cat8(k2, k3), vt, S[1]); S[2] = MFMA16(cat8(k4, k5), vt, S[2]); S[3] = MFMA16(cat8(k6, k7), vt, S[3]); } \
+            { s16x4 k0, k1, k2, k3, k4, k5, k6, k7; \
+              TR8(k0, k1, k2, k3, k4, k5, k6, k7, ka, 32 * 528, 36 * 528, 32 * 528 + 32, 36 * 528 + 32, 32 * 528 + 64, 36 * 528 + 64, 32 * 528 + 96, 36 * 528 + 96); \
+              const bf16x8 vt = dh ? vt11 : vt01; \
+              S[0] = MFMA16(cat8(k0, k1), vt, S[0]); S[1] = MFMA16(cat8(k2, k3), vt, S[1]); S[2] = MFMA16(cat8(k4, k5), vt, S[2]); S[3] = MFMA16(cat8(k6, k7), vt, S[3]); } \
+        } while (0)
 #pragma unroll 1
-        for (int c = 0; c < 128; ++c) {
-            LAS unsigned char* SBc = F.lds + SB_OFF + (c & 1) * SBB; LAS unsigned char* KBc = F.lds + KB_OFF + (c & 1) * KBB; LAS unsigned char* VBc = F.lds + VB_OFF + (c & 1) * VBB;
-#pragma unroll
-            for (int mt = 0; mt < 4; ++mt) { u32x2 wv; wv.x = pk2(S[mt][0], S[mt][1]); wv.y = pk2(S[mt][2], S[mt][3]); *(LAS u32x2*)(SBc + (16 * eh + lr) * 528 + (64 * dq + 16 * mt + 4 * lg) * 2) = wv; }
-#pragma unroll
-            for (int i = 0; i < 4; ++i) { const int id = tid + 512 * i; *(LAS u32x4*)(KBc + (id >> 5) * 528 + (id & 31) * 16) = kr[i]; }
-            if (tid < 256) *(LAS u32x4*)(VBc + (tid >> 2) * 80 + (tid & 3) * 16) = vr;
-            bf16x8 qc[8], pc[2];
-#pragma unroll
-            for (int ks = 0; ks < 8; ++ks) qc[ks] = qf[ks];
-            pc[0] = pf[0]; pc[1] = pf[1];
-            if (c + 1 < 128) P7_LOAD(c + 1);
-            __syncthreads();
-            f32x4 ao = {0.f, 0.f, 0.f, 0.f};
-#pragma unroll
-            for (int ks = 0; ks < 8; ++ks) { const bf16x8 sf = *(const LAS bf16x8*)(SBc + (16 * eh + lr) * 528 + (32 * ks + 8 * lg) * 2); ao = MFMA16(sf, qc[ks], ao); }
-            s16x4 v0, v1, v2, v3;
-            { const unsigned va = (unsigned)(uintptr_t)(VBc + (8 * lg + q_) * 80 + (16 * eh + 4 * p_) * 2);
-              TR4(v0, v1, v2, v3, va, 0, 4 * 80, 32 * 80, 36 * 80); }
-            const bf16x8 vT0 = cat8(v0, v1), vT1 = cat8(v2, v3);
-            ao = MFMA16(vT0, pc[0], ao); ao = MFMA16(vT1, pc[1], ao);
-            { u32x2 wv; wv.x = pk2(ao[0] * rowscale, ao[1] * rowscale); wv.y = pk2(ao[2] * rowscale, ao[3] * rowscale);
-              if (!probe) *(u32x2*)(Vp + (size_t)(c * 64 + 16 * it + lr) * 2048 + 16 * eh + 4 * lg) = wv; else asm volatile("" :: "v"(wv.x), "v"(wv.y)); }
-            const unsigned ka = (unsigned)(uintptr_t)(KBc + (8 * lg + q_) * 528 + (64 * dq + 4 * p_) * 2);
-#pragma unroll
-            for (int ks2 = 0; ks2 < 2; ++ks2) {
-                s16x4 k0, k1, k2, k3, k4, k5, k6, k7;
-                if (ks2 == 0) TR8(k0, k1, k2, k3, k4, k5, k6, k7, ka, 0, 4 * 528, 32, 4 * 528 + 32, 64, 4 * 528 + 64, 96, 4 * 528 + 96);
-                else TR8(k0, k1, k2, k3, k4, k5, k6, k7, ka, 32 * 528, 36 * 528, 32 * 528 + 32, 36 * 528 + 32, 32 * 528 + 64, 36 * 528 + 64, 32 * 528 + 96, 36 * 528 + 96);
-                const bf16x8 vt = ks2 ? vT1 : vT0;
-                if (ks2 == 0) {
-#pragma unroll
-                    for (int mt = 0; mt < 4; ++mt) S[mt] = S[mt] * cd;
-                }
-                S[0] = MFMA16(cat8(k0, k1), vt, S[0]); S[1] = MFMA16(cat8(k2, k3), vt, S[1]); S[2] = MFMA16(cat8(k4, k5), vt, S[2]); S[3] = MFMA16(cat8(k6, k7), vt, S[3]);
-            }
-        }
-#undef P7_LOAD
+        for (int c2 = 0; c2 < 128; c2 += 2) { P7_STEP(c2, RA); P7_STEP(c2 + 1, RB); }
+#undef P7_STEP
         __syncthreads();
-    }
-}
+        if (dh == 0) {
+            LAS unsigned char* OBp = F.lds + OB_OFF + (127 & 1) * OBB;
+            const f32x4 b0 = *(const LAS f32x4*)(OBp + ((it * 2 + 0) * 64 + lane) * 16), b1 = *(const LAS f32x4*)(OBp + ((it * 2 + 1) * 64 + lane) * 16);
+            const f32x4 o0 = (ap0 + b0) * rowscale, o1 = (ap1 + b1) * rowscale;
+            u32x2 w0, w1; w0.x = pk2(o0[0], o0[1]); w0.y = pk2(o0[2], o0[3]); w1.x = pk2(o1[0], o1[1]); w1.y = pk2(o1[2], o1[3]);
+            bf16* op = C.Vp + (size_t)(127 * 64 + 16 * it + lr) * 2048 + 4 * lg;
+            if (!probe) { *(u32x2*)op = w0; *(u32x2*)(op + 16) = w1; } else asm volatile("" :: "v"(w0.x), "v"(w0.y), "v"(w1.x), "v"(w1.y));
+        }
+        __syncthreads();
+    }
+}
+
 
 __device__ __forceinline__ void p8_gn(Frame& F, bool probe) {
     const int gw = blockIdx.x * NWAVES + F.wave, NGW = F.G * NWAVES, lane = F.lane;
@@ -729,7 +767,7 @@
     cg::grid_group grid = cg::this_grid();
     Frame F;
     F.lds = (LAS unsigned char*)lds_raw; F.tid = threadIdx.x; F.lane = F.tid & 63; F.wave = __builtin_amdgcn_readfirstlane(F.tid >> 6); F.G = gridDim.x;
-    F.in = a.in; F.out = a.out; F.ws = a.ws;
+    F.in = a.in; F.out = a.out; F.ws = a.ws; F.pp = (a.flags & 1u) ? (bf16*)(a.ws + 304 * MiB) : (bf16*)a.out;
     unsigned char* ws = a.ws; const unsigned mask = a.mask; const bool probe = (a.flags & 1u) != 0u;
     float* RX = probe ? (float*)(ws + 304 * MiB) : a.out; bf16* RXB = probe ? (bf16*)(ws + 432 * MiB) : (bf16*)(ws + WS_XB); float* RSSQ = probe ? (float*)(ws + 496 * MiB) : (float*)(ws + WS_SSQ);
     volatile LAS unsigned* MISC = (volatile LAS unsigned*)(F.lds + LDS_BYTES - 256);
@@ -744,13 +782,12 @@
 
     if (ON(PH_PREP) || ON(PH_ADAPT)) {
         SEAM();
-        if (ON(PH_ADAPT)) row_pass<2>(F, F.out, nullptr, XB, SSQ);
-        if (ON(PH_PREP)) { p0_weights(F); p0_s5consts(F); row_pass<0>(F, a.in[0], a.in[1], ws + WS_U, nullptr); }
+        if (ON(PH_PREP)) { if (!(a.flags & 2u)) p0_weights(F); if (!(a.flags & 4u)) p0_s5consts(F); if (!(a.flags & 8u)) rows_to_u(F, a.in[0], a.in[1], (bf16*)(ws + WS_U)); }
     }
     if (ON(PH_S5)) { SEAM(); p1_s5(F); }
     if (ON(PH_GLU)) { SEAM();
         pg8::Gemm g{(const bf16*)(ws + WS_YG), (const bf16*)(ws + WS_WGLU), T, D, D}; SO S; S.init(T, D, F.G, (int)blockIdx.x);
-        pg8::EpiResid<true> E{a.in[0], RX, RXB, RSSQ, (const bf16*)(ws + WS_YG), a.in[11]};
+        pg8::EpiResid<true> E{a.in[0], RXB, RSSQ, (const bf16*)(ws + WS_YG), a.in[11]};
         pg8::gemm_phase<pg8::EpiResid<true>, SO, true, true>(F.lds, g, S, E); }
 #define FFN_PHASES(l) do { \
         if (ON(l ? PH_GU1 : PH_GU0)) { SEAM(); \
@@ -759,7 +796,7 @@
             pg8::gemm_phase<pg8::EpiGateUp, SO, true, true>(F.lds, g, S, E); } \
         if (ON(l ? PH_DN1 : PH_DN0)) { SEAM(); \
             pg8::Gemm g{(const bf16*)(ws + WS_H), (const bf16*)(ws + (l ? WS_WDN1 : WS_WDN0)), T, D, FF}; SO S; S.init(T, D, F.G, (int)blockIdx.x); \
-            pg8::EpiResid<false> E{a.out, RX, RXB, RSSQ, nullptr, nullptr}; \
+            pg8::EpiResid<false> E{nullptr, RXB, RSSQ, nullptr, nullptr}; \
             pg8::gemm_phase<pg8::EpiResid<false>, SO, true, true>(F.lds, g, S, E); } } while (0)
     FFN_PHASES(0);
     if (ON(PH_PROJ)) { SEAM();
@@ -771,11 +808,11 @@
     if (ON(PH_GN)) { SEAM(); p8_gn(F, probe); }
     if (ON(PH_WO)) { SEAM();
         pg8::Gemm g{(const bf16*)(ws + WS_SG), (const bf16*)(ws + WS_WO), T, D, 2048}; SO S; S.init(T, D, F.G, (int)blockIdx.x);
-        pg8::EpiResid<false> E{a.out, RX, RXB, RSSQ, nullptr, nullptr};
+        pg8::EpiResid<false> E{nullptr, RXB, RSSQ, nullptr, nullptr};
         pg8::gemm_phase<pg8::EpiResid<false>, SO, true, true>(F.lds, g, S, E); }
     FFN_PHASES(1);
 #undef FFN_PHASES
-    if (ON(PH_FINAL)) { SEAM(); row_pass<1>(F, a.out, a.in[20], RX, nullptr); }
+    if (ON(PH_FINAL)) { SEAM(); rows_final(F, XB, a.in[20], RX); }
 #undef SEAM
 #undef ON
 }
@@ -818,7 +855,10 @@
 #else
     mk::launch(d_in, d_out, d_ws, 0x1fffu, stream);
 #ifdef PROBE_MASK
-    for (int r = 0; r < PROBE_REP; ++r) mk::launch(d_in, d_out, d_ws, PROBE_MASK, stream, 1u);
+#ifndef PROBE_FLAGS
+#define PROBE_FLAGS 0u
+#endif
+    for (int r = 0; r < PROBE_REP; ++r) mk::launch(d_in, d_out, d_ws, PROBE_MASK, stream, 1u | PROBE_FLAGS);
 #endif
 #endif
 }
```

Result: faster. 2.234 ms (-16.0%).
